# Kernel optimization log

Measured on AMD Instinct MI355X. Metric: run time of the kernel, lower is better.

Reference implementation:

```python
"""Hybrid bidirectional encoder trunk (DEPTH layers) applied to two request batches with shared weights.

Inputs:
  x_prompt (BATCH, SEQ, D_MODEL), x_sample (DEC_BATCH, DEC_SEQ, D_MODEL), plus per-layer stacked weights.
Outputs:
  (y_prompt (BATCH, SEQ, D_MODEL), y_sample (DEC_BATCH, DEC_SEQ, D_MODEL)).

Per layer (sandwich RMSNorm around every sub-layer):
  x += 0.5 * post(SwiGLU_1(pre(x)))                      # macaron half-step FFN
  x += post(Mix(pre(x)))                                 # parallel gated token mixers
  x += 0.5 * post(SwiGLU_2(pre(x)))                      # macaron half-step FFN
Mix(u): one combined input projection -> [A: GQA + qk-RMSNorm + 2-D axial rotary,
  B: 2-D neighbourhood attention with relative-position bias, C: bidirectional chunked GLA,
  per-branch sigmoid gates]; each branch projected to D_MODEL, gated sum, one output projection.
"""
import jax, jax.numpy as jnp
from jax import lax
import numpy as np

D_MODEL = 2048
BATCH = 16
SEQ = 2048
DEPTH = 4
DEC_BATCH = 8
DEC_SEQ = 2048

GRID_W = 64
HEAD_DIM = 128
A_Q = D_MODEL // 2
A_HEADS = A_Q // HEAD_DIM
A_KV_HEADS = A_HEADS // 4
A_GROUP = A_HEADS // A_KV_HEADS
A_KV = A_KV_HEADS * HEAD_DIM
ROPE_THETA = 10000.0
Q_BLOCK = 128
B_W = D_MODEL // 4
B_HEADS = B_W // HEAD_DIM
NA_ROWS = 8
NA_COLS = 16
C_V = D_MODEL // 4
C_HEADS = 4
C_DV = C_V // C_HEADS
C_DK = C_DV // 2
C_K = C_HEADS * C_DK
C_RANK = 16
C_TAU = 16.0
C_CHUNK = 64
D_FF = 5632
EPS = 1e-6
N_BRANCH = 3

SPLITS = (A_Q, A_KV, A_KV,
          B_W, B_W, B_W,
          C_K, C_K, C_V, C_V,
          C_RANK, C_RANK,
          D_MODEL, D_MODEL, D_MODEL)
N_IN = sum(SPLITS)
SPLIT_IDX = tuple(int(i) for i in np.cumsum(SPLITS)[:-1])


def rms_norm(x, gain):
    x32 = x.astype(jnp.float32)
    y = x32 * lax.rsqrt(jnp.mean(x32 * x32, axis=-1, keepdims=True) + EPS)
    return (y * gain.astype(jnp.float32)).astype(x.dtype)


def swiglu(x, w_in, w_out):
    g, u = jnp.split(x @ w_in, 2, axis=-1)
    return (jax.nn.silu(g) * u) @ w_out


def axial_rope(n_tok):
    t = jnp.arange(n_tok)
    pos_r = (t // GRID_W).astype(jnp.float32)
    pos_c = (t % GRID_W).astype(jnp.float32)
    half = HEAD_DIM // 2
    inv = ROPE_THETA ** (-jnp.arange(0, half, 2, dtype=jnp.float32) / half)
    ang = jnp.concatenate([pos_r[:, None] * inv, pos_c[:, None] * inv], axis=-1)
    return jnp.cos(ang), jnp.sin(ang)


def apply_rope(x, cos, sin):
    xp = x.astype(jnp.float32).reshape(*x.shape[:-1], HEAD_DIM // 2, 2)
    x1, x2 = xp[..., 0], xp[..., 1]
    c = cos[None, :, None, :]
    s = sin[None, :, None, :]
    out = jnp.stack([x1 * c - x2 * s, x1 * s + x2 * c], axis=-1)
    return out.reshape(x.shape).astype(x.dtype)


def mixer_a(q, k, v, qk_gain, cos, sin):
    bsz, n_tok, _ = q.shape
    q = q.reshape(bsz, n_tok, A_HEADS, HEAD_DIM)
    k = k.reshape(bsz, n_tok, A_KV_HEADS, HEAD_DIM)
    v = v.reshape(bsz, n_tok, A_KV_HEADS, HEAD_DIM)
    q = apply_rope(rms_norm(q, qk_gain[0]), cos, sin)
    k = apply_rope(rms_norm(k, qk_gain[1]), cos, sin)
    n_blk = n_tok // Q_BLOCK
    qb_all = q.reshape(bsz, n_blk, Q_BLOCK, A_KV_HEADS, A_GROUP, HEAD_DIM).transpose(1, 0, 2, 3, 4, 5)
    scale = HEAD_DIM ** -0.5

    def block(qb):
        s = jnp.einsum('bqkgd,bskd->bkgqs', qb, k, preferred_element_type=jnp.float32) * scale
        p = jax.nn.softmax(s, axis=-1).astype(v.dtype)
        return jnp.einsum('bkgqs,bskd->bqkgd', p, v)

    o = lax.map(block, qb_all)
    return o.transpose(1, 0, 2, 3, 4, 5).reshape(bsz, n_tok, A_Q)


def mixer_b(q, k, v, rpb):
    bsz, n_tok, _ = q.shape
    rows = n_tok // GRID_W
    wr = min(NA_ROWS, rows)
    q = q.reshape(bsz, rows, GRID_W, B_HEADS, HEAD_DIM) * (HEAD_DIM ** -0.5)
    k = k.reshape(bsz, rows, GRID_W, B_HEADS, HEAD_DIM)
    v = v.reshape(bsz, rows, GRID_W, B_HEADS, HEAD_DIM)
    cols = jnp.arange(GRID_W)
    col_start = jnp.clip(cols - NA_COLS // 2, 0, GRID_W - NA_COLS)
    col_idx = col_start[:, None] + jnp.arange(NA_COLS)[None, :]
    dc = col_idx - cols[:, None] + (NA_COLS - 1)

    def row_block(r):
        rs = jnp.clip(r - wr // 2, 0, rows - wr)
        kb = lax.dynamic_slice_in_dim(k, rs, wr, axis=1)
        vb = lax.dynamic_slice_in_dim(v, rs, wr, axis=1)
        kw = kb[:, :, col_idx]
        vw = vb[:, :, col_idx]
        dr = rs + jnp.arange(wr) - r + (NA_ROWS - 1)
        bias = rpb[:, dr[:, None, None], dc[None, :, :]]
        qr = lax.dynamic_index_in_dim(q, r, axis=1, keepdims=False)
        s = jnp.einsum('bqhd,bwqjhd->bhqwj', qr, kw, preferred_element_type=jnp.float32)
        s = s + bias.transpose(0, 2, 1, 3)[None].astype(jnp.float32)
        p = jax.nn.softmax(s.reshape(bsz, B_HEADS, GRID_W, wr * NA_COLS), axis=-1)
        p = p.reshape(bsz, B_HEADS, GRID_W, wr, NA_COLS).astype(v.dtype)
        return jnp.einsum('bhqwj,bwqjhd->bqhd', p, vw)

    o = lax.map(row_block, jnp.arange(rows))
    return o.transpose(1, 0, 2, 3, 4).reshape(bsz, n_tok, B_W)


def gla_scan(q, k, v, g):
    bsz, n_tok, n_h, dk = q.shape
    dv = v.shape[-1]
    n_ch = n_tok // C_CHUNK

    def to_chunks(t):
        return t.reshape(bsz, n_ch, C_CHUNK, n_h, t.shape[-1]).transpose(1, 0, 3, 2, 4)

    mask = jnp.tril(jnp.ones((C_CHUNK, C_CHUNK), dtype=bool))

    def step(state, inp):
        qi, ki, vi, gi = inp
        b = jnp.cumsum(gi, axis=-2)
        diff = b[:, :, :, None, :] - b[:, :, None, :, :]
        decay = jnp.exp(jnp.where(mask[:, :, None], diff, -jnp.inf))
        attn = jnp.einsum('bhid,bhjd,bhijd->bhij', qi, ki, decay)
        o = jnp.einsum('bhij,bhjv->bhiv', attn, vi) + jnp.einsum('bhid,bhdv->bhiv', qi * jnp.exp(b), state)
        b_last = b[:, :, -1:, :]
        state = jnp.exp(b_last[:, :, 0, :, None]) * state + jnp.einsum('bhjd,bhjv->bhdv', ki * jnp.exp(b_last - b), vi)
        return state, o

    state0 = jnp.zeros((bsz, n_h, dk, dv), jnp.float32)
    _, o = lax.scan(step, state0, (to_chunks(q), to_chunks(k), to_chunks(v), to_chunks(g)))
    return o.transpose(1, 0, 3, 2, 4).reshape(bsz, n_tok, n_h, dv)


def mixer_c(xq, xk, xv, xog, lr_f, lr_b, w_decay, b_decay, onorm):
    bsz, n_tok, _ = xq.shape
    f32 = jnp.float32
    q = xq.astype(f32).reshape(bsz, n_tok, C_HEADS, C_DK) * (C_DK ** -0.5)
    k = xk.astype(f32).reshape(bsz, n_tok, C_HEADS, C_DK)
    v = xv.astype(f32).reshape(bsz, n_tok, C_HEADS, C_DV)

    def log_decay(lr, w2, b2):
        z = lr.astype(f32) @ w2.astype(f32) + b2.astype(f32)
        return (jax.nn.log_sigmoid(z) / C_TAU).reshape(bsz, n_tok, C_HEADS, C_DK)

    g_f = log_decay(lr_f, w_decay[0], b_decay[0])
    g_b = log_decay(lr_b, w_decay[1], b_decay[1])
    flip = lambda t: jnp.flip(t, axis=1)
    o_f = gla_scan(q, k, v, g_f)
    o_b = flip(gla_scan(flip(q), flip(k), flip(v), flip(g_b)))
    o = rms_norm(o_f + o_b, onorm).reshape(bsz, n_tok, C_V)
    o = o * jax.nn.silu(xog.astype(f32))
    return o.astype(xq.dtype)


def token_mixing(u, w_in, gate_bias, qk_norm_a, rpb_b, w_decay_c, b_decay_c, onorm_c,
                 w_br_a, w_br_b, w_br_c, w_out, cos, sin):
    proj = u @ w_in
    (aq, ak, av, bq, bk, bv, cq, ck, cv, cog, clf, clb, ga, gb, gc) = jnp.split(proj, SPLIT_IDX, axis=-1)
    ya = mixer_a(aq, ak, av, qk_norm_a, cos, sin) @ w_br_a
    yb = mixer_b(bq, bk, bv, rpb_b) @ w_br_b
    yc = mixer_c(cq, ck, cv, cog, clf, clb, w_decay_c, b_decay_c, onorm_c) @ w_br_c
    merged = (jax.nn.sigmoid(ga + gate_bias[0]) * ya
              + jax.nn.sigmoid(gb + gate_bias[1]) * yb
              + jax.nn.sigmoid(gc + gate_bias[2]) * yc)
    return merged @ w_out


def trunk(x, norm_gains, w_in, gate_bias, qk_norm_a, rpb_b, w_decay_c, b_decay_c, onorm_c,
          w_br_a, w_br_b, w_br_c, w_out, w_ffn1_in, w_ffn1_out, w_ffn2_in, w_ffn2_out):
    cos, sin = axial_rope(x.shape[1])
    for l in range(DEPTH):
        ng = norm_gains[l]
        x = x + 0.5 * rms_norm(swiglu(rms_norm(x, ng[0]), w_ffn1_in[l], w_ffn1_out[l]), ng[1])
        mix = token_mixing(rms_norm(x, ng[2]), w_in[l], gate_bias[l], qk_norm_a[l], rpb_b[l],
                           w_decay_c[l], b_decay_c[l], onorm_c[l], w_br_a[l], w_br_b[l], w_br_c[l],
                           w_out[l], cos, sin)
        x = x + rms_norm(mix, ng[3])
        x = x + 0.5 * rms_norm(swiglu(rms_norm(x, ng[4]), w_ffn2_in[l], w_ffn2_out[l]), ng[5])
    return x


def setup_inputs(seed: int = 0) -> dict:
    key = jax.random.key(seed)
    ks = jax.random.split(key, 20)
    f32 = jnp.float32

    def dense(k, shape, fan_in):
        return jax.random.normal(k, shape, f32) * (fan_in ** -0.5)

    return {
        "x_prompt": jax.random.normal(ks[0], (BATCH, SEQ, D_MODEL), f32),
        "x_sample": jax.random.normal(ks[1], (DEC_BATCH, DEC_SEQ, D_MODEL), f32),
        "norm_gains": 1.0 + 0.02 * jax.random.normal(ks[2], (DEPTH, 6, D_MODEL), f32),
        "w_in": dense(ks[3], (DEPTH, D_MODEL, N_IN), D_MODEL),
        "gate_bias": 0.02 * jax.random.normal(ks[4], (DEPTH, N_BRANCH, D_MODEL), f32),
        "qk_norm_a": 1.0 + 0.02 * jax.random.normal(ks[5], (DEPTH, 2, HEAD_DIM), f32),
        "rpb_b": 0.1 * jax.random.normal(ks[6], (DEPTH, B_HEADS, 2 * NA_ROWS - 1, 2 * NA_COLS - 1), f32),
        "w_decay_c": dense(ks[7], (DEPTH, 2, C_RANK, C_K), C_RANK),
        "b_decay_c": 0.1 * jax.random.normal(ks[8], (DEPTH, 2, C_K), f32),
        "onorm_c": 1.0 + 0.02 * jax.random.normal(ks[9], (DEPTH, C_DV), f32),
        "w_br_a": dense(ks[10], (DEPTH, A_Q, D_MODEL), A_Q),
        "w_br_b": dense(ks[11], (DEPTH, B_W, D_MODEL), B_W),
        "w_br_c": dense(ks[12], (DEPTH, C_V, D_MODEL), C_V),
        "w_out": dense(ks[13], (DEPTH, D_MODEL, D_MODEL), D_MODEL),
        "w_ffn1_in": dense(ks[14], (DEPTH, D_MODEL, 2 * D_FF), D_MODEL),
        "w_ffn1_out": dense(ks[15], (DEPTH, D_FF, D_MODEL), D_FF),
        "w_ffn2_in": dense(ks[16], (DEPTH, D_MODEL, 2 * D_FF), D_MODEL),
        "w_ffn2_out": dense(ks[17], (DEPTH, D_FF, D_MODEL), D_FF),
    }


def reference(x_prompt, x_sample, norm_gains, w_in, gate_bias, qk_norm_a, rpb_b, w_decay_c, b_decay_c,
              onorm_c, w_br_a, w_br_b, w_br_c, w_out, w_ffn1_in, w_ffn1_out, w_ffn2_in, w_ffn2_out):
    y_prompt = trunk(x_prompt, norm_gains, w_in, gate_bias, qk_norm_a, rpb_b, w_decay_c, b_decay_c, onorm_c,
                     w_br_a, w_br_b, w_br_c, w_out, w_ffn1_in, w_ffn1_out, w_ffn2_in, w_ffn2_out)
    y_sample = trunk(x_sample, norm_gains, w_in, gate_bias, qk_norm_a, rpb_b, w_decay_c, b_decay_c, onorm_c,
                     w_br_a, w_br_b, w_br_c, w_out, w_ffn1_in, w_ffn1_out, w_ffn2_in, w_ffn2_out)
    return (y_prompt, y_sample)
```

## Files before the change

kernel.hip:

```cpp
#include <hip/hip_runtime.h>
#include <cstdio>
#include <cstdint>

#ifndef ONE_LAUNCH
#define ONE_LAUNCH 1
#endif
#ifndef WGM_FI
#define WGM_FI 4
#endif
#ifndef WGM_FO
#define WGM_FO 2
#endif
#ifndef WGM_M1
#define WGM_M1 4
#endif
#ifndef WGM_M45
#define WGM_M45 4
#endif
#ifndef ATT_DUP
#define ATT_DUP 0
#endif
#ifndef DUP_MASK
#define DUP_MASK 0u
#endif
#ifndef PHASE_MASK
#define PHASE_MASK 0xFFFFFFFFu
#endif

#define GAS __attribute__((address_space(1)))
#define LAS __attribute__((address_space(3)))
typedef unsigned short bf16_t;
typedef short bf16x8 __attribute__((ext_vector_type(8)));
typedef short s16x4 __attribute__((ext_vector_type(4)));
typedef float f32x4 __attribute__((ext_vector_type(4)));
typedef float f32x2 __attribute__((ext_vector_type(2)));
typedef float f32x16 __attribute__((ext_vector_type(16)));
typedef unsigned u32x4 __attribute__((ext_vector_type(4)));
typedef unsigned u32x2 __attribute__((ext_vector_type(2)));

constexpr int M = 49152;
constexpr int SEQ = 2048, NSEQ = 24;
constexpr int D = 2048, FF = 5632, DEPTH = 4;
constexpr int NPROJ = 4608;
constexpr int NGATE = 6144;
constexpr int NIN = 10784, NIN_PAD = 11008;
constexpr int C_AQ = 0, C_AK = 1024, C_AV = 1280, C_BQ = 1536, C_BK = 2048, C_BV = 2560, C_CQ = 3072, C_CK = 3328, C_CV = 3584, C_OG = 4096;
constexpr int C_OC = 3072;
constexpr float EPS = 1e-6f;

constexpr size_t MiB = 1u << 20;
constexpr size_t WS_CTL = 0, CTL_BYTES = 1 * MiB;
constexpr size_t WS_WIN = 2 * MiB;
constexpr size_t WS_WF1I = 45 * MiB;
constexpr size_t WS_WF1O = 89 * MiB;
constexpr size_t WS_WF2I = 111 * MiB;
constexpr size_t WS_WF2O = 155 * MiB;
constexpr size_t WS_WBRA = 177 * MiB;
constexpr size_t WS_WBRB = 181 * MiB;
constexpr size_t WS_WBRC = 183 * MiB;
constexpr size_t WS_WOUT = 185 * MiB;
constexpr size_t WS_XN = 193 * MiB;
constexpr size_t WS_BIG = 385 * MiB;
constexpr size_t WS_PROJ = WS_BIG;
constexpr size_t WS_GATES = WS_BIG + 432 * MiB;
constexpr size_t WS_LR = WS_BIG + 1008 * MiB;
constexpr size_t WS_H = WS_BIG;
constexpr size_t WS_Y = WS_BIG + 528 * MiB;
constexpr size_t WS_OFB = WS_BIG + 1014 * MiB;
constexpr size_t WS_OC = WS_OFB + 48 * MiB;
constexpr size_t WS_MG = WS_OFB + 96 * MiB;
constexpr size_t WS_RSTD = WS_MG + 192 * MiB;
constexpr size_t WS_OA = WS_RSTD + 1 * MiB;
constexpr size_t WS_END = WS_OA + 96 * MiB;
constexpr int CW_Q = 32768;
static_assert(WS_Y + (size_t)M * D * 4 <= WS_LR, "Y inside GATES region");
constexpr int CW_BAR = 4096;

__device__ __forceinline__ unsigned cvt_pk_bf16(float lo, float hi) { unsigned r; asm volatile("v_cvt_pk_bf16_f32 %0, %1, %2" : "=v"(r) : "v"(lo), "v"(hi)); return r; }
__device__ __forceinline__ float bflo(unsigned w) { return __uint_as_float(w << 16); }
__device__ __forceinline__ float bfhi(unsigned w) { return __uint_as_float(w & 0xffff0000u); }
__device__ __forceinline__ float bf2f(bf16_t v) { return __uint_as_float(((unsigned)v) << 16); }
__device__ __forceinline__ bf16_t f2bf(float f) { unsigned u = __float_as_uint(f); return (bf16_t)((u + 0x7fffu + ((u >> 16) & 1u)) >> 16); }
__device__ __forceinline__ float wave_sum(float v) {
#pragma unroll
    for (int o = 1; o < 64; o <<= 1) v += __shfl_xor(v, o);
    return v;
}
__device__ __forceinline__ float wave_max(float v) {
#pragma unroll
    for (int o = 1; o < 64; o <<= 1) v = fmaxf(v, __shfl_xor(v, o));
    return v;
}
__device__ __forceinline__ int opaque_tid() { int t = threadIdx.x; asm volatile("" : "+v"(t)); return t; }
__device__ __forceinline__ unsigned char* opq(unsigned char* p) { asm volatile("" : "+s"(p)); return p; }
__device__ __forceinline__ const float* lds_ptr(volatile LAS unsigned long long* tab, int i) { const unsigned long long v = tab[i];
    const unsigned lo = __builtin_amdgcn_readfirstlane((unsigned)v), hi = __builtin_amdgcn_readfirstlane((unsigned)(v >> 32)); return (const float*)(((unsigned long long)hi << 32) | lo); }
#define LDS_WAIT() asm volatile("s_waitcnt lgkmcnt(0)" ::: "memory")
#define VM_WAIT() asm volatile("s_waitcnt vmcnt(0)" ::: "memory")

namespace pg8 {
constexpr int BM = 256, BK = 64, HALF = 128, HTB = HALF * BK * 2, STAGE_BYTES = 8 * HTB, NXCD = 8;
__host__ __device__ __forceinline__ int lds_byte(int r, int c) { const int st = (r >> 4) * 2 + (c >> 5), rr = r & 15, cc = c & 31, ob = rr * 64 + cc * 2; return st * 1024 + (ob ^ (((ob >> 9) & 1) << 5)); }
__host__ __device__ __forceinline__ void stage_rc(int b, int& R, int& C) { const int st = b / 1024, sb = b % 1024, swz = sb ^ (((sb >> 9) & 1) << 5); R = (st >> 1) * 16 + swz / 64; C = (st & 1) * 32 + (swz % 64) / 2; }
__host__ __device__ __forceinline__ int perm32(int rho) { const int n = rho >> 4, i = rho & 15; return 8 * (i >> 2) + 4 * n + (i & 3); }

struct Unit { int pm, pn; };
struct Gemm { const bf16_t* A; const bf16_t* Bt; int M, N, K, lda; };

struct StaticOrder {
    int nM, nN, nwg, G, c, WGM;
    __host__ __device__ void init(int M_, int N_, int G_, int c_, int wgm_ = 4) { nM = M_ / BM; nN = N_ / BM; nwg = nM * nN; G = G_; c = c_; WGM = wgm_; }
    __host__ __device__ bool next(int i, Unit& u) const {
        const long L = (long)i * G + c; if (L >= nwg) return false;
        int wgid = (int)L; { const int q = nwg / NXCD, r = nwg % NXCD, xcd = wgid % NXCD, off = wgid / NXCD; wgid = (xcd < r ? xcd * (q + 1) : r * (q + 1) + (xcd - r) * q) + off; }
        const int nig = WGM * nN, gid = wgid / nig, fm = gid * WGM, gsz = (nM - fm) < WGM ? (nM - fm) : WGM;
        u.pm = fm + ((wgid % nig) % gsz); u.pn = (wgid % nig) / gsz; return true;
    }
    __device__ __forceinline__ void a_ready(const Unit&) const {}
    __device__ __forceinline__ void done(const Unit&) const {}
};

struct EpiF32 {
    static constexpr bool PERM = false, AFTER_DRAIN = false;
    float* C; int ldc;
    __device__ __forceinline__ void operator()(const f32x4 (&acc)[2][2][4][2], const Unit& u, int wr, int wc, int fr, int fq) const {
        const int row0 = u.pm * BM + wr * 64 + fr, col0 = u.pn * BM + wc * 32 + 4 * fq;
#pragma unroll
        for (int ai = 0; ai < 2; ++ai)
#pragma unroll
            for (int m = 0; m < 4; ++m) { float* rowp = C + (size_t)(row0 + ai * HALF + m * 16) * ldc + col0;
#pragma unroll
                for (int bj = 0; bj < 2; ++bj)
#pragma unroll
                    for (int n = 0; n < 2; ++n) *(f32x4*)(rowp + bj * HALF + n * 16) = acc[ai][bj][m][n]; }
    }
};
struct EpiBf16Plain {
    static constexpr bool PERM = true, AFTER_DRAIN = false;
    bf16_t* C; int ldc;
    __device__ __forceinline__ void operator()(const f32x4 (&acc)[2][2][4][2], const Unit& u, int wr, int wc, int fr, int fq) const {
        const int row0 = u.pm * BM + wr * 64 + fr, col0 = u.pn * BM + wc * 32 + 8 * fq;
#pragma unroll
        for (int ai = 0; ai < 2; ++ai)
#pragma unroll
            for (int m = 0; m < 4; ++m) { bf16_t* p = C + (size_t)(row0 + ai * HALF + m * 16) * ldc + col0;
#pragma unroll
                for (int bj = 0; bj < 2; ++bj) { const f32x4 v0 = acc[ai][bj][m][0], v1 = acc[ai][bj][m][1];
                    u32x4 w; w.x = cvt_pk_bf16(v0[0], v0[1]); w.y = cvt_pk_bf16(v0[2], v0[3]); w.z = cvt_pk_bf16(v1[0], v1[1]); w.w = cvt_pk_bf16(v1[2], v1[3]);
                    *(u32x4*)(p + bj * HALF) = w; } }
    }
};
__device__ __forceinline__ float silu_f(float g) { return g * __builtin_amdgcn_rcpf(1.0f + __builtin_amdgcn_exp2f(-1.4426950408889634f * g)); }
__device__ __forceinline__ float sigmoid_f(float g) { return __builtin_amdgcn_rcpf(1.0f + __builtin_amdgcn_exp2f(-1.4426950408889634f * g)); }
struct EpiSwiGLU {
    static constexpr bool PERM = true, AFTER_DRAIN = false;
    bf16_t* H; const float* rstd;
    __device__ __forceinline__ void operator()(const f32x4 (&acc)[2][2][4][2], const Unit& u, int wr, int wc, int fr, int fq) const {
        const int row0 = u.pm * BM + wr * 64 + fr, col0 = u.pn * HALF + wc * 32 + 8 * fq;
#pragma unroll
        for (int ai = 0; ai < 2; ++ai)
#pragma unroll
            for (int m = 0; m < 4; ++m) { bf16_t* p = H + (size_t)(row0 + ai * HALF + m * 16) * FF + col0; const float rs = rstd[row0 + ai * HALF + m * 16];
                const f32x4 g0 = acc[ai][0][m][0] * rs, g1 = acc[ai][0][m][1] * rs, u0 = acc[ai][1][m][0] * rs, u1 = acc[ai][1][m][1] * rs;
                u32x4 w; w.x = cvt_pk_bf16(silu_f(g0[0]) * u0[0], silu_f(g0[1]) * u0[1]); w.y = cvt_pk_bf16(silu_f(g0[2]) * u0[2], silu_f(g0[3]) * u0[3]);
                w.z = cvt_pk_bf16(silu_f(g1[0]) * u1[0], silu_f(g1[1]) * u1[1]); w.w = cvt_pk_bf16(silu_f(g1[2]) * u1[2], silu_f(g1[3]) * u1[3]);
                *(u32x4*)p = w; }
    }
};
struct EpiProj {
    static constexpr bool PERM = true, AFTER_DRAIN = false;
    bf16_t* PROJ; bf16_t* GATES; float* LR; const float* gbias; const float* rstd;
    __device__ __forceinline__ void operator()(const f32x4 (&acc)[2][2][4][2], const Unit& u, int wr, int wc, int fr, int fq) const {
        const int row0 = u.pm * BM + wr * 64 + fr;
        if (u.pn < 18) {
            const int col0 = u.pn * BM + wc * 32 + 8 * fq;
#pragma unroll
            for (int ai = 0; ai < 2; ++ai)
#pragma unroll
                for (int m = 0; m < 4; ++m) { bf16_t* p = PROJ + (size_t)(row0 + ai * HALF + m * 16) * NPROJ + col0; const float rs = rstd[row0 + ai * HALF + m * 16];
#pragma unroll
                    for (int bj = 0; bj < 2; ++bj) { const f32x4 v0 = acc[ai][bj][m][0] * rs, v1 = acc[ai][bj][m][1] * rs;
                        u32x4 w; w.x = cvt_pk_bf16(v0[0], v0[1]); w.y = cvt_pk_bf16(v0[2], v0[3]); w.z = cvt_pk_bf16(v1[0], v1[1]); w.w = cvt_pk_bf16(v1[2], v1[3]);
                        *(u32x4*)(p + bj * HALF) = w; } }
        } else if (u.pn < 42) {
            const int col0 = (u.pn - 18) * BM + wc * 32 + 8 * fq;
#pragma unroll
            for (int bj = 0; bj < 2; ++bj) {
                const f32x4 b0 = *(const f32x4*)(gbias + col0 + bj * HALF), b1 = *(const f32x4*)(gbias + col0 + bj * HALF + 4);
#pragma unroll
                for (int ai = 0; ai < 2; ++ai)
#pragma unroll
                    for (int m = 0; m < 4; ++m) { bf16_t* p = GATES + (size_t)(row0 + ai * HALF + m * 16) * NGATE + col0 + bj * HALF; const float rs = rstd[row0 + ai * HALF + m * 16];
                        const f32x4 v0 = acc[ai][bj][m][0] * rs + b0, v1 = acc[ai][bj][m][1] * rs + b1;
                        u32x4 w; w.x = cvt_pk_bf16(sigmoid_f(v0[0]), sigmoid_f(v0[1])); w.y = cvt_pk_bf16(sigmoid_f(v0[2]), sigmoid_f(v0[3]));
                        w.z = cvt_pk_bf16(sigmoid_f(v1[0]), sigmoid_f(v1[1])); w.w = cvt_pk_bf16(sigmoid_f(v1[2]), sigmoid_f(v1[3]));
                        *(u32x4*)p = w; }
                asm volatile("" ::: "memory"); }
        } else {
            if (wc == 0) {
#pragma unroll
                for (int ai = 0; ai < 2; ++ai)
#pragma unroll
                    for (int m = 0; m < 4; ++m) { float* p = LR + (size_t)(row0 + ai * HALF + m * 16) * 32 + 8 * fq; const float rs = rstd[row0 + ai * HALF + m * 16];
                        *(f32x4*)p = acc[ai][0][m][0] * rs; *(f32x4*)(p + 4) = acc[ai][0][m][1] * rs; }
            }
        }
    }
};
template <bool FIRST> struct EpiMerge {
    static constexpr bool PERM = true, AFTER_DRAIN = false;
    const bf16_t* G; bf16_t* MG;
    __device__ __forceinline__ void operator()(const f32x4 (&acc)[2][2][4][2], const Unit& u, int wr, int wc, int fr, int fq) const {
        const int row0 = u.pm * BM + wr * 64 + fr, col0 = u.pn * BM + wc * 32 + 8 * fq;
#pragma unroll
        for (int ai = 0; ai < 2; ++ai)
#pragma unroll
            for (int m = 0; m < 4; ++m) { const size_t r = (size_t)(row0 + ai * HALF + m * 16);
#pragma unroll
                for (int bj = 0; bj < 2; ++bj) { const u32x4 g = *(const u32x4*)(G + r * NGATE + col0 + bj * HALF);
                    const f32x4 v0 = acc[ai][bj][m][0], v1 = acc[ai][bj][m][1];
                    float o[8] = { bflo(g.x) * v0[0], bfhi(g.x) * v0[1], bflo(g.y) * v0[2], bfhi(g.y) * v0[3], bflo(g.z) * v1[0], bfhi(g.z) * v1[1], bflo(g.w) * v1[2], bfhi(g.w) * v1[3] };
                    bf16_t* p = MG + r * D + col0 + bj * HALF;
                    if (!FIRST) { const u32x4 old = *(const u32x4*)p;
                        o[0] += bflo(old.x); o[1] += bfhi(old.x); o[2] += bflo(old.y); o[3] += bfhi(old.y); o[4] += bflo(old.z); o[5] += bfhi(old.z); o[6] += bflo(old.w); o[7] += bfhi(old.w); }
                    u32x4 w; w.x = cvt_pk_bf16(o[0], o[1]); w.y = cvt_pk_bf16(o[2], o[3]); w.z = cvt_pk_bf16(o[4], o[5]); w.w = cvt_pk_bf16(o[6], o[7]);
                    *(u32x4*)p = w; }
                asm volatile("" ::: "memory"); }
    }
};

template <class Epi, class Sched, bool ALIGN_EPI = false, bool SP2 = false>
__device__ __forceinline__ void gemm_phase(LAS unsigned char* lds, const Gemm g, const Sched& S, const Epi& E) {
    const int tid = opaque_tid(), wid = __builtin_amdgcn_readfirstlane(tid >> 6), lane = tid & 63, wr = wid >> 2, wc = wid & 3, fr = lane & 15, fq = lane >> 4;
    const int K = g.K, nt = K / BK, lda = g.lda;
    unsigned voffA[2], voffB[2];
#pragma unroll
    for (int i = 0; i < 2; ++i) { int R, C; stage_rc(tid * 16 + i * 8192, R, C); const int Rb = Epi::PERM ? ((R & ~31) + perm32(R & 31)) : R;
        voffA[i] = (unsigned)(R * lda + C) * 2u; voffB[i] = (unsigned)(Rb * K + C) * 2u; }
    const unsigned kstep = (unsigned)(BK * 2);
    const unsigned hstepA = (unsigned)HALF * (unsigned)lda * 2u, hstepB = (unsigned)HALF * (unsigned)K * 2u;
    const unsigned tstepA = 2u * hstepA, tstepB = 2u * hstepB;
    const unsigned ldsw = (unsigned)wid * 1024u;
    const int aoff = lds_byte(wr * 64 + fr, fq * 8), boff = lds_byte(wc * 32 + fr, fq * 8);
    const char* const baseA = (const char*)g.A; const char* const baseB = (const char*)g.Bt;
#define PG8_SA(b, h) (((b) * 2 + (h)) * HTB)
#define PG8_SB(b, h) ((4 + (b) * 2 + (h)) * HTB)
#define PG8_STAGE(bufoff, gbase, goff, voff) do { _Pragma("unroll") for (int _i = 0; _i < 2; ++_i) \
        __builtin_amdgcn_global_load_lds((const unsigned*)((gbase) + (size_t)(unsigned)((goff) + (voff)[_i])), (LAS unsigned*)(lds + (bufoff) + ldsw + _i * 8192), 16, 0, 0); } while (0)
#define PG8_LDA(dst, b, h) do { _Pragma("unroll") for (int m = 0; m < 4; ++m) _Pragma("unroll") for (int k = 0; k < 2; ++k) dst[m][k] = *(const LAS bf16x8*)(lds + PG8_SA(b, h) + aoff + m * 2048 + k * 1024); } while (0)
#define PG8_LDB(dst, b, h) do { _Pragma("unroll") for (int n = 0; n < 2; ++n) _Pragma("unroll") for (int k = 0; k < 2; ++k) dst[n][k] = *(const LAS bf16x8*)(lds + PG8_SB(b, h) + boff + n * 2048 + k * 1024); } while (0)
#define PG8_MMA(ai, bj, At, Bt) do { __builtin_amdgcn_s_setprio(1); _Pragma("unroll") for (int m = 0; m < 4; ++m) _Pragma("unroll") for (int n = 0; n < 2; ++n) _Pragma("unroll") for (int k = 0; k < 2; ++k) \
        acc[ai][bj][m][n] = __builtin_amdgcn_mfma_f32_16x16x32_bf16(Bt[n][k], At[m][k], acc[ai][bj][m][n], 0, 0, 0); __builtin_amdgcn_s_setprio(0); } while (0)
#define PG8_WAIT_V(n) asm volatile("s_waitcnt vmcnt(" #n ")" ::: "memory")
#define PG8_WAIT_L(n) asm volatile("s_waitcnt lgkmcnt(" #n ")" ::: "memory")
#define PG8_BAR __builtin_amdgcn_s_barrier()
#define PG8_SCHED __builtin_amdgcn_sched_barrier(0)
    Unit cur, nxt; int ui = 0;
    if (!S.next(0, cur)) return;
    f32x4 acc[2][2][4][2];
#pragma unroll
    for (int a = 0; a < 2; ++a)
#pragma unroll
        for (int b = 0; b < 2; ++b)
#pragma unroll
            for (int m = 0; m < 4; ++m)
#pragma unroll
                for (int n = 0; n < 2; ++n) acc[a][b][m][n] = (f32x4){0.f, 0.f, 0.f, 0.f};
    bf16x8 At[4][2], B0[2][2], B1[2][2];
    unsigned cA = (unsigned)cur.pm * tstepA, cB = (unsigned)cur.pn * tstepB;
    S.a_ready(cur);
    if constexpr (SP2) {
        PG8_STAGE(PG8_SB(0, 0), baseB, cB, voffB); PG8_STAGE(PG8_SB(0, 1), baseB, cB + hstepB, voffB); PG8_STAGE(PG8_SA(0, 0), baseA, cA, voffA); PG8_STAGE(PG8_SA(0, 1), baseA, cA + hstepA, voffA);
        if (wr == 1) PG8_BAR;
        PG8_WAIT_V(2); PG8_BAR;
        PG8_STAGE(PG8_SB(1, 0), baseB, cB + kstep, voffB); PG8_STAGE(PG8_SA(1, 0), baseA, cA + kstep, voffA); PG8_STAGE(PG8_SB(1, 1), baseB, cB + hstepB + kstep, voffB);
        PG8_WAIT_V(6); PG8_BAR;
    } else {
        PG8_STAGE(PG8_SB(0, 0), baseB, cB, voffB); PG8_STAGE(PG8_SA(0, 0), baseA, cA, voffA); PG8_STAGE(PG8_SB(0, 1), baseB, cB + hstepB, voffB); PG8_STAGE(PG8_SA(0, 1), baseA, cA + hstepA, voffA);
        if (wr == 1) PG8_BAR;
        PG8_WAIT_V(4); PG8_BAR;
        PG8_STAGE(PG8_SB(1, 0), baseB, cB + kstep, voffB); PG8_STAGE(PG8_SA(1, 0), baseA, cA + kstep, voffA); PG8_STAGE(PG8_SB(1, 1), baseB, cB + hstepB + kstep, voffB);
        PG8_WAIT_V(6); PG8_BAR;
    }
    for (;;) {
        const bool has_next = S.next(ui + 1, nxt);
        const unsigned nA = has_next ? (unsigned)nxt.pm * tstepA : cA, nB = has_next ? (unsigned)nxt.pn * tstepB : cB;
        for (int t = 0; t < nt; t += 2) {
            const bool last = (t == nt - 2);
            const unsigned a1 = cA + (unsigned)(t + 1) * kstep;
            const unsigned a2 = last ? nA : cA + (unsigned)(t + 2) * kstep, b2 = last ? nB : cB + (unsigned)(t + 2) * kstep;
            const unsigned a3 = a2 + kstep, b3 = b2 + kstep;
            if (last && has_next) S.a_ready(nxt);
            if constexpr (SP2) {
            PG8_LDB(B0, 0, 0); PG8_LDB(B1, 0, 1); PG8_SCHED; PG8_LDA(At, 0, 0); PG8_STAGE(PG8_SA(1, 1), baseA, a1 + hstepA, voffA);
            PG8_WAIT_V(8); PG8_WAIT_L(0); PG8_BAR; PG8_MMA(0, 0, At, B0); PG8_MMA(0, 1, At, B1); PG8_BAR; PG8_SCHED;
            PG8_LDA(At, 0, 1); PG8_STAGE(PG8_SB(0, 0), baseB, b2, voffB); PG8_STAGE(PG8_SB(0, 1), baseB, b2 + hstepB, voffB); PG8_STAGE(PG8_SA(0, 0), baseA, a2, voffA);
            PG8_WAIT_V(8); PG8_WAIT_L(0); PG8_BAR; PG8_MMA(1, 0, At, B0); PG8_MMA(1, 1, At, B1); PG8_BAR; PG8_SCHED;
            PG8_LDB(B0, 1, 0); PG8_LDB(B1, 1, 1); PG8_SCHED; PG8_LDA(At, 1, 0); PG8_STAGE(PG8_SA(0, 1), baseA, a2 + hstepA, voffA);
            PG8_WAIT_V(8); PG8_WAIT_L(0); PG8_BAR; PG8_MMA(0, 0, At, B0); PG8_MMA(0, 1, At, B1); PG8_BAR; PG8_SCHED;
            PG8_LDA(At, 1, 1); PG8_STAGE(PG8_SB(1, 0), baseB, b3, voffB); PG8_STAGE(PG8_SB(1, 1), baseB, b3 + hstepB, voffB); PG8_STAGE(PG8_SA(1, 0), baseA, a3, voffA);
            PG8_WAIT_V(8); PG8_WAIT_L(0); PG8_BAR; PG8_MMA(1, 0, At, B0); PG8_MMA(1, 1, At, B1); PG8_BAR; PG8_SCHED;
            } else {
            PG8_LDB(B0, 0, 0); PG8_SCHED; PG8_LDA(At, 0, 0); PG8_STAGE(PG8_SA(1, 1), baseA, a1 + hstepA, voffA);
            PG8_WAIT_L(8); PG8_BAR; PG8_WAIT_L(0); PG8_MMA(0, 0, At, B0); PG8_BAR; PG8_SCHED;
            PG8_LDB(B1, 0, 1); PG8_STAGE(PG8_SB(0, 0), baseB, b2, voffB);
            PG8_BAR; PG8_WAIT_L(0); PG8_MMA(0, 1, At, B1); PG8_BAR;
            PG8_LDA(At, 0, 1); PG8_STAGE(PG8_SA(0, 0), baseA, a2, voffA);
            PG8_BAR; PG8_WAIT_L(0); PG8_MMA(1, 0, At, B0); PG8_BAR; PG8_SCHED;
            PG8_STAGE(PG8_SB(0, 1), baseB, b2 + hstepB, voffB);
            PG8_WAIT_V(6); PG8_BAR; PG8_MMA(1, 1, At, B1); PG8_BAR;
            PG8_LDB(B0, 1, 0); PG8_SCHED; PG8_LDA(At, 1, 0); PG8_STAGE(PG8_SA(0, 1), baseA, a2 + hstepA, voffA);
            PG8_WAIT_L(8); PG8_BAR; PG8_WAIT_L(0); PG8_MMA(0, 0, At, B0); PG8_BAR; PG8_SCHED;
            PG8_LDB(B1, 1, 1); PG8_STAGE(PG8_SB(1, 0), baseB, b3, voffB);
            PG8_BAR; PG8_WAIT_L(0); PG8_MMA(0, 1, At, B1); PG8_BAR;
            PG8_LDA(At, 1, 1); PG8_STAGE(PG8_SA(1, 0), baseA, a3, voffA);
            PG8_BAR; PG8_WAIT_L(0); PG8_MMA(1, 0, At, B0); PG8_BAR; PG8_SCHED;
            PG8_STAGE(PG8_SB(1, 1), baseB, b3 + hstepB, voffB);
            PG8_WAIT_V(6); PG8_BAR; PG8_MMA(1, 1, At, B1); PG8_BAR;
            }
        }
        if constexpr (ALIGN_EPI) { if (wr == 0) PG8_BAR; }
        if constexpr (!Epi::AFTER_DRAIN) { E(acc, cur, wr, wc, fr, fq); S.done(cur); }
        if (!has_next) break;
#pragma unroll
        for (int a = 0; a < 2; ++a)
#pragma unroll
            for (int b = 0; b < 2; ++b)
#pragma unroll
                for (int m = 0; m < 4; ++m)
#pragma unroll
                    for (int n = 0; n < 2; ++n) acc[a][b][m][n] = (f32x4){0.f, 0.f, 0.f, 0.f};
        cur = nxt; cA = nA; cB = nB; ++ui;
        if constexpr (ALIGN_EPI) { if (wr == 1) PG8_BAR; }
    }
    PG8_WAIT_V(0);
    if constexpr (!ALIGN_EPI) { if (wr == 0) PG8_BAR; }
    PG8_BAR;
#undef PG8_SA
#undef PG8_SB
#undef PG8_STAGE
#undef PG8_LDA
#undef PG8_LDB
#undef PG8_MMA
#undef PG8_WAIT_V
#undef PG8_WAIT_L
#undef PG8_BAR
#undef PG8_SCHED
}
}

namespace att {
constexpr int DH = 128, NW = 8, QBLK = 32, KVBLK = 64;
constexpr float SCALE = 0.088388347648318440f;
constexpr float THR = 8.f;
constexpr int LD = NPROJ, LDO = 1024;
constexpr size_t SHM_V = KVBLK * DH * 2, SHM_K = KVBLK * DH * 2, SHM_ATTN = 2 * SHM_V + 2 * SHM_K + NW * 64 * 4;
#define KSWZ(row, colB) ((row) * 256 + ((colB) ^ (((row) & 7) << 4)))
#define SBAR() __builtin_amdgcn_sched_barrier(0)
__device__ __forceinline__ int crow(int r, int hi) { return (r & 3) + 8 * (r >> 2) + 4 * hi; }
__device__ __forceinline__ void partialSM(f32x16& p0, f32x16& p1, float& m_reg, float& mn, float& alpha) {
  constexpr float C = SCALE * 1.4426950408889634f;
  float pmax = p0[0];
#pragma unroll
  for (int r = 1; r < 16; ++r) pmax = fmaxf(pmax, p0[r]);
#pragma unroll
  for (int r = 0; r < 16; ++r) pmax = fmaxf(pmax, p1[r]);
  { auto rr = __builtin_amdgcn_permlane32_swap(__float_as_uint(pmax), __float_as_uint(pmax), false, false);
    pmax = fmaxf(__uint_as_float(rr[0]), __uint_as_float(rr[1])); }
  if (__builtin_expect(__all(pmax - m_reg <= THR / SCALE), 1)) { mn = m_reg; alpha = 1.f; }
  else { mn = fmaxf(m_reg, pmax); alpha = __builtin_amdgcn_exp2f((m_reg - mn) * C); m_reg = mn; }
  float mnC = -mn * C;
#pragma unroll
  for (int r = 0; r < 16; ++r) p0[r] = fmaf(p0[r], C, mnC);
#pragma unroll
  for (int r = 0; r < 16; ++r) p1[r] = fmaf(p1[r], C, mnC);
#pragma unroll
  for (int r = 0; r < 16; ++r) p0[r] = __builtin_amdgcn_exp2f(p0[r]);
}
__device__ __forceinline__ void finishSM(f32x16& p0, f32x16& p1, float alpha, float& l_reg, bf16x8& pa0, bf16x8& pa1, bf16x8& pa2, bf16x8& pa3) {
#pragma unroll
  for (int r = 0; r < 16; ++r) p1[r] = __builtin_amdgcn_exp2f(p1[r]);
  float ps = 0;
#pragma unroll
  for (int r = 0; r < 16; ++r) ps += p0[r];
#pragma unroll
  for (int r = 0; r < 16; ++r) ps += p1[r];
  { auto rr = __builtin_amdgcn_permlane32_swap(__float_as_uint(ps), __float_as_uint(ps), false, false);
    ps = __uint_as_float(rr[0]) + __uint_as_float(rr[1]); }
  l_reg = l_reg * alpha + ps;
#define PK4(P, BASE, OUT) do { unsigned a0 = cvt_pk_bf16(P[BASE + 0], P[BASE + 1]), a1 = cvt_pk_bf16(P[BASE + 2], P[BASE + 3]);   \
    unsigned b0 = cvt_pk_bf16(P[BASE + 4], P[BASE + 5]), b1 = cvt_pk_bf16(P[BASE + 6], P[BASE + 7]);                              \
    auto r0 = __builtin_amdgcn_permlane32_swap(a0, b0, false, false); auto r1 = __builtin_amdgcn_permlane32_swap(a1, b1, false, false); \
    u32x4 w = {r0[0], r1[0], r0[1], r1[1]}; OUT = *reinterpret_cast<bf16x8*>(&w); } while (0)
  PK4(p0, 0, pa0); PK4(p0, 8, pa1); PK4(p1, 0, pa2); PK4(p1, 8, pa3);
#undef PK4
}
__device__ __forceinline__ void qkt(f32x16& p0, f32x16& p1, const bf16_t* Ks, const bf16x8* qr, int r32, int hi) {
  p0 = f32x16{}; p1 = f32x16{};
#pragma unroll
  for (int d0 = 0; d0 < 8; ++d0) { int cb = (d0 * 16 + hi * 8) * 2;
    bf16x8 b0 = *reinterpret_cast<const bf16x8*>((const char*)Ks + KSWZ(r32, cb));
    bf16x8 b1 = *reinterpret_cast<const bf16x8*>((const char*)Ks + KSWZ(32 + r32, cb));
    p0 = __builtin_amdgcn_mfma_f32_32x32x16_bf16(b0, qr[d0], p0, 0, 0, 0);
    p1 = __builtin_amdgcn_mfma_f32_32x32x16_bf16(b1, qr[d0], p1, 0, 0, 0); }
}
__device__ __forceinline__ int v_st(int k, int c) { const int kk = (k & ~0xC) | ((k & 4) << 1) | ((k & 8) >> 1); return ((kk >> 3) * 4 + (c >> 5)) * 512 + ((kk & 7) * 32 + (c & 31)) * 2; }
__device__ __forceinline__ int v_rd_base(int lane) { return ((lane & 3) << 3) | (((lane >> 2) & 3) << 6) | (((lane >> 4) & 1) << 5) | (((lane >> 5) & 1) << 8); }
constexpr int v_rd_off(int d0, int ks, int half) { return d0 * 512 + ks * 4096 + half * 2048; }
template <int OFF> __device__ __forceinline__ s16x4 tr_read(int vb) {
  s16x4 r; asm volatile("ds_read_b64_tr_b16 %0, %1 offset:%2" : "=&v"(r) : "v"(vb), "i"(OFF) : "memory"); return r;
}
template <int D0> __device__ __forceinline__ void pv_one(f32x16& od, int vb, bf16x8 pa0, bf16x8 pa1, bf16x8 pa2, bf16x8 pa3) {
  const s16x4 l0 = tr_read<v_rd_off(D0, 0, 0)>(vb), h0 = tr_read<v_rd_off(D0, 0, 1)>(vb), l1 = tr_read<v_rd_off(D0, 1, 0)>(vb), h1 = tr_read<v_rd_off(D0, 1, 1)>(vb);
  const s16x4 l2 = tr_read<v_rd_off(D0, 2, 0)>(vb), h2 = tr_read<v_rd_off(D0, 2, 1)>(vb), l3 = tr_read<v_rd_off(D0, 3, 0)>(vb), h3 = tr_read<v_rd_off(D0, 3, 1)>(vb);
  asm volatile("s_waitcnt lgkmcnt(0)" ::: "memory"); SBAR();
#define PK(L, H) (bf16x8){L[0], L[1], L[2], L[3], H[0], H[1], H[2], H[3]}
  od = __builtin_amdgcn_mfma_f32_32x32x16_bf16(pa0, PK(l0, h0), od, 0, 0, 0);
  od = __builtin_amdgcn_mfma_f32_32x32x16_bf16(pa1, PK(l1, h1), od, 0, 0, 0);
  od = __builtin_amdgcn_mfma_f32_32x32x16_bf16(pa2, PK(l2, h2), od, 0, 0, 0);
  od = __builtin_amdgcn_mfma_f32_32x32x16_bf16(pa3, PK(l3, h3), od, 0, 0, 0);
#undef PK
}
__device__ __forceinline__ void pv_d0(f32x16* o, int vb, bf16x8 pa0, bf16x8 pa1, bf16x8 pa2, bf16x8 pa3) {
  pv_one<0>(o[0], vb, pa0, pa1, pa2, pa3); pv_one<1>(o[1], vb, pa0, pa1, pa2, pa3); pv_one<2>(o[2], vb, pa0, pa1, pa2, pa3); pv_one<3>(o[3], vb, pa0, pa1, pa2, pa3);
}
__device__ __forceinline__ void attn_dense_body(const bf16_t* Qb, const bf16_t* __restrict__ Kh, const bf16_t* __restrict__ Vh, bf16_t* Ob, int seq, char* lds) {
  const int tid = opaque_tid(), wid = tid >> 6, lane = tid & 63, r32 = lane & 31, hi = lane >> 5;
  bf16_t* V_lds = (bf16_t*)lds; bf16_t* K_lds = (bf16_t*)(lds + 2 * SHM_V);
  float* ws = (float*)(lds + 2 * SHM_V + 2 * SHM_K) + wid * 64; float* li_l = ws; float* al_l = ws + 32;
  float m_reg = -1e30f, l_reg = 0; f32x16 o[4] = {}; bf16x8 qr[8];
  const bf16_t* Qw = Qb + (long)(wid * QBLK + r32) * LD + hi * 8;
#pragma unroll
  for (int d0 = 0; d0 < 8; ++d0) qr[d0] = *reinterpret_cast<const bf16x8*>(Qw + d0 * 16);
  const int sr = tid >> 4, sc = (tid & 15) * 8, vst0 = v_st(sr, sc), vst1 = v_st(32 + sr, sc);
  const int vb0 = (int)(uintptr_t)V_lds + v_rd_base(lane);
  struct { bf16x8 vs0, vs1, ks0, ks1; } sr_[1];
#define SLOAD(i, k0) do { sr_[i].vs0 = *reinterpret_cast<const bf16x8*>(&Vh[(long)((k0) + sr) * LD + sc]); sr_[i].vs1 = *reinterpret_cast<const bf16x8*>(&Vh[(long)((k0) + 32 + sr) * LD + sc]); \
    sr_[i].ks0 = *reinterpret_cast<const bf16x8*>(&Kh[(long)((k0) + sr) * LD + sc]); sr_[i].ks1 = *reinterpret_cast<const bf16x8*>(&Kh[(long)((k0) + 32 + sr) * LD + sc]); } while (0)
#define SWRITE(b, i) do { *(bf16x8*)((char*)V_lds + (b) * SHM_V + vst0) = sr_[i].vs0;          \
    *(bf16x8*)((char*)V_lds + (b) * SHM_V + vst1) = sr_[i].vs1; int kc = sc * 2;               \
    *(bf16x8*)((char*)K_lds + (b) * SHM_K + KSWZ(sr, kc)) = sr_[i].ks0;                       \
    *(bf16x8*)((char*)K_lds + (b) * SHM_K + KSWZ(32 + sr, kc)) = sr_[i].ks1; } while (0)
#define SWAIT() asm volatile("s_waitcnt vmcnt(0)" ::: "memory")
#define RESC(a) do { if (__any((a) < 1.f)) { if (hi == 0) al_l[r32] = (a); asm volatile("s_waitcnt lgkmcnt(0)" ::: "memory"); \
    _Pragma("unroll") for (int d = 0; d < 4; ++d) _Pragma("unroll") for (int r = 0; r < 16; ++r) o[d][r] *= al_l[crow(r, hi)]; } } while (0)
  f32x16 pA0, pA1, pB0, pB1; float mnA, mnB, alA, alB; bf16x8 pa0, pa1, pa2, pa3; const int NT = seq / KVBLK;
  constexpr int SE = 0, SO = 0;
  SLOAD(SE, 0); asm volatile("s_waitcnt vmcnt(0)" ::: "memory"); SWRITE(0, SE); __syncthreads();
  qkt(pA0, pA1, K_lds, qr, r32, hi); partialSM(pA0, pA1, m_reg, mnA, alA);
  SLOAD(SO, KVBLK);
  SWAIT(); SWRITE(1, SO); __syncthreads();
  for (int j = 1; j + 1 < NT; j += 2) {
    SBAR(); qkt(pB0, pB1, (bf16_t*)((char*)K_lds + SHM_K), qr, r32, hi);
    finishSM(pA0, pA1, alA, l_reg, pa0, pa1, pa2, pa3); SBAR();
    SLOAD(SO, (j + 1) * KVBLK); SBAR();
    pv_d0(o, vb0, pa0, pa1, pa2, pa3); partialSM(pB0, pB1, m_reg, mnB, alB);
    __syncthreads(); SWAIT(); SWRITE(0, SE);
    RESC(alB); __syncthreads();
    SBAR(); qkt(pA0, pA1, K_lds, qr, r32, hi);
    finishSM(pB0, pB1, alB, l_reg, pa0, pa1, pa2, pa3); SBAR();
    SLOAD(SE, (j + 2) * KVBLK); SBAR();
    pv_d0(o, vb0 + (int)SHM_V, pa0, pa1, pa2, pa3); partialSM(pA0, pA1, m_reg, mnA, alA);
    __syncthreads(); SWAIT(); SWRITE(1, SO);
    RESC(alA); __syncthreads();
  }
  SBAR(); qkt(pB0, pB1, (bf16_t*)((char*)K_lds + SHM_K), qr, r32, hi);
  finishSM(pA0, pA1, alA, l_reg, pa0, pa1, pa2, pa3); SBAR();
  pv_d0(o, vb0, pa0, pa1, pa2, pa3); partialSM(pB0, pB1, m_reg, mnB, alB);
  __syncthreads(); RESC(alB);
  finishSM(pB0, pB1, alB, l_reg, pa0, pa1, pa2, pa3); SBAR();
  pv_d0(o, vb0 + (int)SHM_V, pa0, pa1, pa2, pa3);
  if (hi == 0) li_l[r32] = l_reg; asm volatile("s_waitcnt lgkmcnt(0)" ::: "memory");
  float rli[16];
#pragma unroll
  for (int r = 0; r < 16; ++r) rli[r] = __builtin_amdgcn_rcpf(li_l[crow(r, hi)]);
  bf16_t* Ow = Ob + (long)(wid * QBLK) * LDO;
#pragma unroll
  for (int r = 0; r < 16; ++r) { int orow = crow(r, hi);
#pragma unroll
    for (int d0 = 0; d0 < 4; ++d0) Ow[(long)orow * LDO + d0 * 32 + r32] = f2bf(o[d0][r] * rli[r]); }
  __syncthreads();
#undef SLOAD
#undef SWRITE
#undef SWAIT
#undef RESC
}
}

constexpr int RING_BYTES = 131072;
constexpr int LDSCTL_OFF = RING_BYTES, MISC_OFF = LDSCTL_OFF + 320, PTAB_OFF = LDSCTL_OFF + 1024;
constexpr int LDS_BYTES = 147456;

#define XB_TMO      128
#define XB_XCNT(j)  (256  + 64 * (j))
#define XB_XSUB(j)  (1280 + 64 * (j))
#define XB_XGEN(j)  (2304 + 64 * (j))
#define XB_TOP      3328
#define XB_TOPGEN   3392
#define XCD_BAR_WORDS 3456
#define XB_SPIN_CAP (1u << 22)
__device__ __forceinline__ unsigned xb_ld(unsigned* p)              { return __hip_atomic_load(p, __ATOMIC_RELAXED, __HIP_MEMORY_SCOPE_AGENT); }
__device__ __forceinline__ unsigned xb_add(unsigned* p, unsigned v) { return __hip_atomic_fetch_add(p, v, __ATOMIC_RELAXED, __HIP_MEMORY_SCOPE_AGENT); }
__device__ __forceinline__ unsigned xb_xcc_id() { return (unsigned)__builtin_amdgcn_s_getreg((3 << 11) | 20) & 0xFu; }
#define XB_SPIN(cond, bar) do { unsigned _sp = 0; while (cond) { __builtin_amdgcn_s_sleep(1); \
    if ((++_sp & 255u) == 0u) { if (xb_ld(&(bar)[XB_TMO])) break; if (_sp > XB_SPIN_CAP) { atomicAdd(&(bar)[XB_TMO], 1u); break; } } } } while (0)
struct XcdBarrier { unsigned* bar; unsigned x; volatile LAS unsigned* st; };
__device__ __forceinline__ XcdBarrier xcd_barrier_post(unsigned* bar, volatile LAS unsigned* st) {
    XcdBarrier b; b.bar = bar; b.x = xb_xcc_id(); b.st = st;
    if (threadIdx.x == 0) (void)xb_add(&bar[XB_XCNT(b.x)], 1u);
    return b;
}
__device__ __forceinline__ void xcd_barrier_complete(unsigned* bar, unsigned x, unsigned& nloc, unsigned& nx) {
    const unsigned G = gridDim.x * gridDim.y * gridDim.z;
    unsigned sum, cnt, mine, sp = 0u;
    for (;;) {
        sum = 0u; cnt = 0u;
        for (unsigned j = 0; j < 16; ++j) { const unsigned c = xb_ld(&bar[XB_XCNT(j)]); sum += c; cnt += (c > 0u) ? 1u : 0u; }
        mine = xb_ld(&bar[XB_XCNT(x)]);
        if (sum == G) break;
        __builtin_amdgcn_s_sleep(1);
        if ((++sp & 255u) == 0u) { if (xb_ld(&bar[XB_TMO])) break; if (sp > XB_SPIN_CAP) { atomicAdd(&bar[XB_TMO], 1u); break; } }
    }
    nloc = mine > 0u ? mine : 1u; nx = cnt > 0u ? cnt : 1u;
}
__device__ __forceinline__ XcdBarrier xcd_barrier_setup(unsigned* bar, volatile LAS unsigned* st) {
    XcdBarrier b = xcd_barrier_post(bar, st);
    if (threadIdx.x == 0) { unsigned nloc, nx; xcd_barrier_complete(bar, b.x, nloc, nx); st[0] = nloc; st[1] = nx; }
    __syncthreads();
    return b;
}
__device__ __forceinline__ void xcd_barrier(const XcdBarrier& b) {
    asm volatile("s_waitcnt vmcnt(0)" ::: "memory");
    __syncthreads();
    if (threadIdx.x == 0) {
        unsigned* bar = b.bar; unsigned bx = b.x;
        asm volatile("" : "+s"(bar), "+s"(bx));
        __builtin_amdgcn_s_waitcnt(0);
        const unsigned nloc = b.st[0], nx = b.st[1];
        const unsigned old = xb_add(&bar[XB_XSUB(bx)], 1u);
        const unsigned gen = old / nloc;
        if (old + 1u == (gen + 1u) * nloc) {
            __builtin_amdgcn_fence(__ATOMIC_RELEASE, "agent");
            asm volatile("s_waitcnt vmcnt(0)" ::: "memory");
            const unsigned og = xb_add(&bar[XB_TOP], 1u);
            const unsigned tg = og / nx;
            if (og + 1u == (tg + 1u) * nx) xb_add(&bar[XB_TOPGEN], 1u);
            else XB_SPIN(xb_ld(&bar[XB_TOPGEN]) == tg, bar);
            __builtin_amdgcn_fence(__ATOMIC_ACQUIRE, "agent");
            xb_add(&bar[XB_XGEN(bx)], 1u);
            asm volatile("s_waitcnt vmcnt(0)" ::: "memory");
        } else {
            XB_SPIN(xb_ld(&bar[XB_XGEN(bx)]) == gen, bar);
            __builtin_amdgcn_fence(__ATOMIC_ACQUIRE, "agent");
            asm volatile("s_waitcnt vmcnt(0)" ::: "memory");
        }
    }
    __syncthreads();
}

__device__ __forceinline__ void transpose_item(const float* W, int ldw, int K, int k0, int srccol0, bf16_t* WT, int dstrow0, LAS float* scr, int lane, const float* kgain = nullptr) {
    constexpr int P = 36;
    const int n4 = (lane & 7) * 4, kr = lane >> 3;
    f32x4 v[8];
    if (srccol0 >= 0) {
#pragma unroll
        for (int i = 0; i < 8; ++i) v[i] = *(const f32x4*)(W + (size_t)(k0 + 8 * i + kr) * ldw + srccol0 + n4);
        if (kgain) {
#pragma unroll
            for (int i = 0; i < 8; ++i) v[i] = v[i] * kgain[k0 + 8 * i + kr];
        }
    } else {
#pragma unroll
        for (int i = 0; i < 8; ++i) v[i] = (f32x4){0.f, 0.f, 0.f, 0.f};
    }
#pragma unroll
    for (int i = 0; i < 8; ++i) *(LAS f32x4*)(scr + (8 * i + kr) * P + n4) = v[i];
    LDS_WAIT(); asm volatile("" ::: "memory");
    const int c = lane & 7;
#pragma unroll
    for (int j = 0; j < 4; ++j) { const int n = (lane >> 3) + 8 * j; const LAS float* s = scr + (8 * c) * P + n;
        u32x4 o; o.x = cvt_pk_bf16(s[0 * P], s[1 * P]); o.y = cvt_pk_bf16(s[2 * P], s[3 * P]); o.z = cvt_pk_bf16(s[4 * P], s[5 * P]); o.w = cvt_pk_bf16(s[6 * P], s[7 * P]);
        *(u32x4*)(WT + (size_t)(dstrow0 + n) * K + k0 + 8 * c) = o; }
    LDS_WAIT(); asm volatile("" ::: "memory");
}
struct LayerW { const float *w_in, *w_bra, *w_brb, *w_brc, *w_out, *f1i, *f1o, *f2i, *f2o, *ng; };
__device__ __forceinline__ void phase_weights(const LayerW& w, unsigned char* ws, LAS unsigned char* lds, int gw, int NGW, int wave, int lane) {
    LAS float* scr = (LAS float*)(lds + wave * 16384);
    constexpr int I_IN = (NIN_PAD / 32) * (D / 64);
    constexpr int I_FI = (2 * FF / 32) * (D / 64);
    constexpr int I_FO = (D / 32) * (FF / 64);
    constexpr int I_BA = (D / 32) * (1024 / 64);
    constexpr int I_BB = (D / 32) * (512 / 64);
    constexpr int I_WO = (D / 32) * (D / 64);
    constexpr int NITEMS = I_IN + 2 * I_FI + 2 * I_FO + I_BA + 2 * I_BB + I_WO;
    for (int it = gw; it < NITEMS; it += NGW) {
        int r = it;
        if (r < I_IN) { const int nb = r % (NIN_PAD / 32), kb = r / (NIN_PAD / 32); const int d0 = nb * 32;
            const int src = d0 < 4608 ? d0 : (d0 < 10752 ? d0 + 32 : (d0 < 10784 ? 4608 + (d0 - 10752) : -1));
            transpose_item(w.w_in, NIN, D, kb * 64, src, (bf16_t*)(ws + WS_WIN), d0, scr, lane, w.ng + 2 * D); continue; } r -= I_IN;
        if (r < 2 * I_FI) { const int which = r / I_FI; r -= which * I_FI; const int nb = r % (2 * FF / 32), kb = r / (2 * FF / 32); const int d0 = nb * 32;
            const int t = d0 >> 8, within = d0 & 255; const int src = within < 128 ? 128 * t + within : FF + 128 * t + (within - 128);
            transpose_item(which ? w.f2i : w.f1i, 2 * FF, D, kb * 64, src, (bf16_t*)(ws + (which ? WS_WF2I : WS_WF1I)), d0, scr, lane, w.ng + (which ? 4 * D : 0)); continue; } r -= 2 * I_FI;
        if (r < 2 * I_FO) { const int which = r / I_FO; r -= which * I_FO; const int nb = r % (D / 32), kb = r / (D / 32);
            transpose_item(which ? w.f2o : w.f1o, D, FF, kb * 64, nb * 32, (bf16_t*)(ws + (which ? WS_WF2O : WS_WF1O)), nb * 32, scr, lane); continue; } r -= 2 * I_FO;
        if (r < I_BA) { const int nb = r % (D / 32), kb = r / (D / 32);
            transpose_item(w.w_bra, D, 1024, kb * 64, nb * 32, (bf16_t*)(ws + WS_WBRA), nb * 32, scr, lane); continue; } r -= I_BA;
        if (r < 2 * I_BB) { const int which = r / I_BB; r -= which * I_BB; const int nb = r % (D / 32), kb = r / (D / 32);
            transpose_item(which ? w.w_brc : w.w_brb, D, 512, kb * 64, nb * 32, (bf16_t*)(ws + (which ? WS_WBRC : WS_WBRB)), nb * 32, scr, lane); continue; } r -= 2 * I_BB;
        { const int nb = r % (D / 32), kb = r / (D / 32);
            transpose_item(w.w_out, D, D, kb * 64, nb * 32, (bf16_t*)(ws + WS_WOUT), nb * 32, scr, lane); }
    }
}
__device__ __forceinline__ void phase_norm(bf16_t* XB, const bf16_t* Y, float* RSTD, float* OUT, const float* gpost, float coef, int gw, int NGW, int lane) {
    for (int m = gw; m < M; m += NGW) {
        const u32x2* xr = (const u32x2*)(XB + (size_t)m * D) + lane; const u32x2* yr = (const u32x2*)(Y + (size_t)m * D) + lane;
        f32x4 x[8], y[8]; float s = 0.f;
#pragma unroll
        for (int j = 0; j < 8; ++j) { const u32x2 t = yr[64 * j], q = xr[64 * j]; y[j] = (f32x4){bflo(t.x), bfhi(t.x), bflo(t.y), bfhi(t.y)}; x[j] = (f32x4){bflo(q.x), bfhi(q.x), bflo(q.y), bfhi(q.y)};
            s += (y[j].x * y[j].x + y[j].y * y[j].y) + (y[j].z * y[j].z + y[j].w * y[j].w); }
        const float rstd = coef * (1.0f / sqrtf(wave_sum(s) * (1.0f / D) + EPS));
        float s2 = 0.f;
#pragma unroll
        for (int j = 0; j < 8; ++j) { const f32x4 g = ((const f32x4*)gpost)[lane + 64 * j]; x[j] = x[j] + y[j] * g * rstd; s2 += (x[j].x * x[j].x + x[j].y * x[j].y) + (x[j].z * x[j].z + x[j].w * x[j].w); }
        if (OUT) { f32x4* xo = (f32x4*)(OUT + (size_t)m * D) + lane;
#pragma unroll
            for (int j = 0; j < 8; ++j) xo[64 * j] = x[j];
        } else {
            u32x2* o8 = (u32x2*)(XB + (size_t)m * D) + lane;
#pragma unroll
            for (int j = 0; j < 8; ++j) { u32x2 w; w.x = cvt_pk_bf16(x[j].x, x[j].y); w.y = cvt_pk_bf16(x[j].z, x[j].w); o8[64 * j] = w; }
            const float r2 = 1.0f / sqrtf(wave_sum(s2) * (1.0f / D) + EPS);
            if (lane == 0) RSTD[m] = r2;
        }
    }
}
__device__ __forceinline__ void phase_prep(bf16_t* PROJ, const float* qk_gain  , LAS unsigned char* lds, int gw, int NGW, int tid, int lane) {
    LAS f32x2* cs = (LAS f32x2*)lds;
    for (int i = tid; i < 2048; i += 512) { const int pos = i >> 5, mi = i & 31; const float inv = powf(10000.0f, -(float)mi / 32.0f); float s, c; sincosf((float)pos * inv, &s, &c); cs[i] = (f32x2){c, s}; }
    __syncthreads();
    const float gq0 = qk_gain[2 * lane], gq1 = qk_gain[2 * lane + 1], gk0 = qk_gain[128 + 2 * lane], gk1 = qk_gain[128 + 2 * lane + 1];
    for (int m = gw; m < M; m += NGW) {
        const int t = m & (SEQ - 1), pr = t >> 6, pc = t & 63;
        const f32x2 c_s = cs[((lane < 32) ? pr : pc) * 32 + (lane & 31)];
        unsigned* row = (unsigned*)(PROJ + (size_t)m * NPROJ);
        unsigned v[10];
#pragma unroll
        for (int h = 0; h < 10; ++h) v[h] = row[h * 64 + lane];
#pragma unroll
        for (int h = 0; h < 10; ++h) {
            const float x1 = bflo(v[h]), x2 = bfhi(v[h]);
            const float rstd = 1.0f / sqrtf(wave_sum(x1 * x1 + x2 * x2) * (1.0f / 128.0f) + EPS);
            const float n1 = x1 * rstd * (h < 8 ? gq0 : gk0), n2 = x2 * rstd * (h < 8 ? gq1 : gk1);
            row[h * 64 + lane] = cvt_pk_bf16(n1 * c_s.x - n2 * c_s.y, n1 * c_s.y + n2 * c_s.x);
        }
    }
    __syncthreads();
}
__device__ __forceinline__ void tr_pair(unsigned base, int pitch, int row0, int col0, int lane, s16x4& lo, s16x4& hi) {
    const int g = lane >> 4, i = lane & 15;
    const unsigned addr = base + (unsigned)((row0 + 4 * g + (i >> 2)) * pitch + (col0 + 4 * (i & 3)) * 2);
    asm volatile("ds_read_b64_tr_b16 %0, %1" : "=&v"(lo) : "v"(addr) : "memory");
    asm volatile("ds_read_b64_tr_b16 %0, %1" : "=&v"(hi) : "v"(addr + (unsigned)(16 * pitch)) : "memory");
}
#define TR_JOIN(L, H) ((bf16x8){L[0], L[1], L[2], L[3], H[0], H[1], H[2], H[3]})
__device__ __forceinline__ bf16x8 pack8(const float* x) { u32x4 w; w.x = cvt_pk_bf16(x[0], x[1]); w.y = cvt_pk_bf16(x[2], x[3]); w.z = cvt_pk_bf16(x[4], x[5]); w.w = cvt_pk_bf16(x[6], x[7]); return *reinterpret_cast<bf16x8*>(&w); }
__device__ __forceinline__ void na_unit(bf16_t* PROJ, LAS unsigned char* lds, int u) {
    const int tid = opaque_tid(), lane = tid & 63, w = __builtin_amdgcn_readfirstlane(tid >> 6);
    constexpr int PV = 272, O_V = 0, O_RPB = 2 * 64 * PV;
    LAS float* rpbs = (LAS float*)(lds + O_RPB);
    const unsigned lbase = (unsigned)(uintptr_t)lds;
    const int ib = w & 3, vh = w >> 2;
    {
        int lane_o = lane; asm volatile("" : "+v"(lane_o));
        const int g = lane_o >> 4, li = lane_o & 15;
        const int r = u & 31, h = (u >> 5) & 3, b = u >> 7;
        const int rs = min(max(r - 4, 0), 24);
        const int c = 16 * ib + li, cs0 = min(max(c - 8, 0), 48);
        const size_t tq = (size_t)b * SEQ + r * 64 + c;
        bf16x8 qf[4];
#pragma unroll
        for (int ks = 0; ks < 4; ++ks) qf[ks] = *(const bf16x8*)(PROJ + tq * NPROJ + C_BQ + h * 128 + 32 * ks + 8 * g);
        int jbv[4], dcv[4];
#pragma unroll
        for (int rr = 0; rr < 4; ++rr) { const int km = 4 * g + rr; jbv[rr] = (cs0 + 15 - km) >> 4; dcv[rr] = 16 * jbv[rr] + km - c + 15; }
        f32x4 o[4];
#pragma unroll
        for (int vt = 0; vt < 4; ++vt) o[vt] = (f32x4){0.f, 0.f, 0.f, 0.f};
        float m_run = -1e30f, l_run = 0.f;
        const int sr = tid >> 4, sc = (tid & 15) * 8;
        const int jlo = ib > 1 ? ib - 1 : 0, jhi = ib < 2 ? ib + 1 : 3;
        bf16x8 kf[4][4], vr0, vr1;
#define NA_LOADK(kr_) do { const size_t kt_ = (size_t)b * SEQ + (size_t)(rs + (kr_)) * 64; \
            _Pragma("unroll") for (int jb = 0; jb < 4; ++jb) if (jb >= jlo && jb <= jhi) { const bf16_t* kp = PROJ + (kt_ + 16 * jb + li) * NPROJ + C_BK + h * 128 + 8 * g; \
                _Pragma("unroll") for (int ks = 0; ks < 4; ++ks) kf[jb][ks] = *(const bf16x8*)(kp + 32 * ks); } } while (0)
#define NA_LOADV(kr_) do { const size_t kt_ = (size_t)b * SEQ + (size_t)(rs + (kr_)) * 64; \
            vr0 = *(const bf16x8*)(PROJ + (kt_ + sr) * NPROJ + C_BV + h * 128 + sc); vr1 = *(const bf16x8*)(PROJ + (kt_ + sr + 32) * NPROJ + C_BV + h * 128 + sc); } while (0)
        NA_LOADV(0); NA_LOADK(0);
        for (int kr = 0; kr < 8; ++kr) {
            *(LAS bf16x8*)(lds + O_V + (kr & 1) * 64 * PV + sr * PV + sc * 2) = vr0; *(LAS bf16x8*)(lds + O_V + (kr & 1) * 64 * PV + (sr + 32) * PV + sc * 2) = vr1;
            if (kr + 1 < 8) NA_LOADV(kr + 1);
            f32x4 s[4];
#pragma unroll
            for (int jb = 0; jb < 4; ++jb) { s[jb] = (f32x4){0.f, 0.f, 0.f, 0.f};
                if (jb >= jlo && jb <= jhi) {
#pragma unroll
                    for (int ks = 0; ks < 4; ++ks) s[jb] = __builtin_amdgcn_mfma_f32_16x16x32_bf16(kf[jb][ks], qf[ks], s[jb], 0, 0, 0); } }
            if (kr + 1 < 8) NA_LOADK(kr + 1);
            const int dr = rs + kr - r + 7;
            float mx = -1e30f;
#pragma unroll
            for (int rr = 0; rr < 4; ++rr) { const float bias = rpbs[(h * 15 + dr) * 31 + dcv[rr]];
#pragma unroll
                for (int jb = 0; jb < 4; ++jb) { const float v = (jb == jbv[rr]) ? s[jb][rr] * 0.088388347648318440f + bias : -1e30f; s[jb][rr] = v; mx = fmaxf(mx, v); } }
            mx = fmaxf(mx, __shfl_xor(mx, 16)); mx = fmaxf(mx, __shfl_xor(mx, 32));
            const float m_new = fmaxf(m_run, mx), alpha = __expf(m_run - m_new);
            m_run = m_new;
            float ps = 0.f;
#pragma unroll
            for (int jb = 0; jb < 4; ++jb)
#pragma unroll
                for (int rr = 0; rr < 4; ++rr) { const float p = (jb == jbv[rr]) ? __expf(s[jb][rr] - m_new) : 0.f; s[jb][rr] = p; ps += p; }
            l_run = l_run * alpha + ps;
            bf16x8 pfr[2];
#pragma unroll
            for (int ss = 0; ss < 2; ++ss) { const float t[8] = {s[2 * ss][0], s[2 * ss][1], s[2 * ss][2], s[2 * ss][3], s[2 * ss + 1][0], s[2 * ss + 1][1], s[2 * ss + 1][2], s[2 * ss + 1][3]}; pfr[ss] = pack8(t); }
            __syncthreads();
            s16x4 vl[4][2], vhh[4][2];
            {
                const unsigned vbase = lbase + O_V + (unsigned)((kr & 1) * 64 * PV + (4 * g + (li >> 2)) * PV + (64 * vh + 4 * (li & 3)) * 2);
                asm volatile("ds_read_b64_tr_b16 %0, %16 offset:0\n\t"
                         "ds_read_b64_tr_b16 %1, %16 offset:4352\n\t"
                         "ds_read_b64_tr_b16 %2, %16 offset:8704\n\t"
                         "ds_read_b64_tr_b16 %3, %16 offset:13056\n\t"
                         "ds_read_b64_tr_b16 %4, %16 offset:32\n\t"
                         "ds_read_b64_tr_b16 %5, %16 offset:4384\n\t"
                         "ds_read_b64_tr_b16 %6, %16 offset:8736\n\t"
                         "ds_read_b64_tr_b16 %7, %16 offset:13088\n\t"
                         "ds_read_b64_tr_b16 %8, %16 offset:64\n\t"
                         "ds_read_b64_tr_b16 %9, %16 offset:4416\n\t"
                         "ds_read_b64_tr_b16 %10, %16 offset:8768\n\t"
                         "ds_read_b64_tr_b16 %11, %16 offset:13120\n\t"
                         "ds_read_b64_tr_b16 %12, %16 offset:96\n\t"
                         "ds_read_b64_tr_b16 %13, %16 offset:4448\n\t"
                         "ds_read_b64_tr_b16 %14, %16 offset:8800\n\t"
                         "ds_read_b64_tr_b16 %15, %16 offset:13152\n\t"
                         "s_waitcnt lgkmcnt(0)"
                         : "=&v"(vl[0][0]), "=&v"(vhh[0][0]), "=&v"(vl[0][1]), "=&v"(vhh[0][1]), "=&v"(vl[1][0]), "=&v"(vhh[1][0]), "=&v"(vl[1][1]), "=&v"(vhh[1][1]), "=&v"(vl[2][0]), "=&v"(vhh[2][0]), "=&v"(vl[2][1]), "=&v"(vhh[2][1]), "=&v"(vl[3][0]), "=&v"(vhh[3][0]), "=&v"(vl[3][1]), "=&v"(vhh[3][1])
                         : "v"(vbase) : "memory");
            }
            __builtin_amdgcn_sched_barrier(0);
#pragma unroll
            for (int vt = 0; vt < 4; ++vt) { o[vt] = o[vt] * alpha;
#pragma unroll
                for (int ss = 0; ss < 2; ++ss) o[vt] = __builtin_amdgcn_mfma_f32_16x16x32_bf16(TR_JOIN(vl[vt][ss], vhh[vt][ss]), pfr[ss], o[vt], 0, 0, 0); }
        }
#undef NA_LOADK
#undef NA_LOADV
        l_run += __shfl_xor(l_run, 16); l_run += __shfl_xor(l_run, 32);
        const float inv = 1.0f / l_run;
#pragma unroll
        for (int vt = 0; vt < 4; ++vt) { u32x2 ov; ov.x = cvt_pk_bf16(o[vt].x * inv, o[vt].y * inv); ov.y = cvt_pk_bf16(o[vt].z * inv, o[vt].w * inv);
            *(u32x2*)(PROJ + tq * NPROJ + C_BQ + h * 128 + 64 * vh + 16 * vt + 4 * g) = ov; }
        __syncthreads();
    }
}
__device__ __forceinline__ void na_load_bias(const float* rpb, LAS unsigned char* lds) {
    const int tid = opaque_tid(); LAS float* rpbs = (LAS float*)(lds + 2 * 64 * 272);
    __syncthreads();
    for (int i = tid; i < 4 * 15 * 31; i += 512) rpbs[i] = rpb[i];
    __syncthreads();
}
__device__ __forceinline__ float logsig16(float z) { return (fminf(z, 0.f) - __logf(1.0f + __expf(-fabsf(z)))) * (1.0f / 16.0f); }
__device__ __forceinline__ void gla_seq_unit(const bf16_t* PROJ, const float* LR, const float* w_decay  , const float* b_decay  , bf16_t* OFB, bf16_t* OC, const float* onorm,
                                             LAS unsigned char* lds, int b, int h) {
    const int tid = opaque_tid(), lane = tid & 63, w = __builtin_amdgcn_readfirstlane(tid >> 6);
    constexpr int P64 = 144, PV = 272;
    constexpr int O_Q = 0, O_K = 9216, O_KH = 18432, O_V = 27648, O_S = 45056, O_DEC = 63488, O_W2 = 63744;
    const unsigned lbase = (unsigned)(uintptr_t)lds;
    const int ib = w & 3, vh = w >> 2, g = lane >> 4, li = lane & 15;
    LAS float* w2s = (LAS float*)(lds + O_W2);
    LAS float* gns = (LAS float*)(lds + 68608);
    __syncthreads(); if (tid < 128) gns[tid] = onorm[tid];
    LAS float* red = (LAS float*)(lds + 68096);
  for (int dir = 0; dir < 2; ++dir) {
    __syncthreads();
    for (int i = tid; i < 16 * 64; i += 512) w2s[i] = w_decay[dir * 4096 + (i >> 6) * 256 + h * 64 + (i & 63)];
    if (tid < 64) w2s[1024 + tid] = b_decay[dir * 256 + h * 64 + tid];
    for (int i = tid; i < 128 * 72 / 2; i += 512) ((LAS unsigned*)(lds + O_S))[i] = 0u;
    f32x4 S[4];
#pragma unroll
    for (int vt = 0; vt < 4; ++vt) S[vt] = (f32x4){0.f, 0.f, 0.f, 0.f};
    const int dcol = 8 * w;
    const int sr = tid >> 4, sc = (tid & 15) * 8;
    f32x4 lr4[4]; u32x4 qraw, kraw; bf16x8 vst0, vst1;
    u32x2 ofr[4], ogr[4];
#define GLA_LOAD_O(cc_) do { const int c_ = 31 - (cc_); const size_t mi_ = (size_t)b * SEQ + c_ * 64 + 16 * ib + li; \
        _Pragma("unroll") for (int vt = 0; vt < 4; ++vt) { ofr[vt] = *(const u32x2*)(OFB + mi_ * 512 + h * 128 + 64 * vh + 16 * vt + 4 * g); ogr[vt] = *(const u32x2*)(PROJ + mi_ * NPROJ + C_OG + h * 128 + 64 * vh + 16 * vt + 4 * g); } } while (0)
#define GLA_LOAD(cc_) do { const int c_ = dir ? 31 - (cc_) : (cc_); const size_t m0_ = (size_t)b * SEQ + c_ * 64, m_ = m0_ + lane; \
        _Pragma("unroll") for (int j = 0; j < 4; ++j) lr4[j] = ((const f32x4*)(LR + m_ * 32 + dir * 16))[j]; \
        qraw = *(const u32x4*)(PROJ + m_ * NPROJ + C_CQ + h * 64 + dcol); kraw = *(const u32x4*)(PROJ + m_ * NPROJ + C_CK + h * 64 + dcol); \
        vst0 = *(const bf16x8*)(PROJ + (m0_ + sr) * NPROJ + C_CV + h * 128 + sc); vst1 = *(const bf16x8*)(PROJ + (m0_ + sr + 32) * NPROJ + C_CV + h * 128 + sc); } while (0)
#pragma unroll
    for (int vt = 0; vt < 4; ++vt) { ofr[vt] = (u32x2){0u, 0u}; ogr[vt] = (u32x2){0u, 0u}; }
    GLA_LOAD(0);
    if (dir) GLA_LOAD_O(0);
    __syncthreads();
    for (int cc = 0; cc < 32; ++cc) {
        const int c = dir ? 31 - cc : cc; const size_t m0 = (size_t)b * SEQ + c * 64;
        {
            f32x4 z0 = *(const LAS f32x4*)(w2s + 1024 + dcol), z1 = *(const LAS f32x4*)(w2s + 1024 + dcol + 4);
#pragma unroll
            for (int j = 0; j < 4; ++j)
#pragma unroll
                for (int rr = 0; rr < 4; ++rr) { const int r = 4 * j + rr; z0 = z0 + *(const LAS f32x4*)(w2s + r * 64 + dcol) * lr4[j][rr]; z1 = z1 + *(const LAS f32x4*)(w2s + r * 64 + dcol + 4) * lr4[j][rr]; }
            float bs[8];
#pragma unroll
            for (int e = 0; e < 4; ++e) { bs[e] = logsig16(z0[e]); bs[4 + e] = logsig16(z1[e]); }
            if (dir == 0) {
#pragma unroll
                for (int off = 1; off < 64; off <<= 1)
#pragma unroll
                    for (int e = 0; e < 8; ++e) { const float t = __shfl_up(bs[e], off); if (lane >= off) bs[e] += t; }
            } else {
#pragma unroll
                for (int off = 1; off < 64; off <<= 1)
#pragma unroll
                    for (int e = 0; e < 8; ++e) { const float t = __shfl_down(bs[e], off); if (lane + off < 64) bs[e] += t; }
            }
            const float q[8] = {bflo(qraw.x), bfhi(qraw.x), bflo(qraw.y), bfhi(qraw.y), bflo(qraw.z), bfhi(qraw.z), bflo(qraw.w), bfhi(qraw.w)};
            const float k[8] = {bflo(kraw.x), bfhi(kraw.x), bflo(kraw.y), bfhi(kraw.y), bflo(kraw.z), bfhi(kraw.z), bflo(kraw.w), bfhi(kraw.w)};
            float qt[8], kt[8], kh[8], dc[8];
#pragma unroll
            for (int e = 0; e < 8; ++e) { const float be = __shfl(bs[e], dir ? 0 : 63);
                qt[e] = q[e] * 0.125f * __expf(bs[e]); kt[e] = k[e] * __expf(-bs[e]); kh[e] = k[e] * __expf(be - bs[e]); dc[e] = __expf(be); }
            *(LAS bf16x8*)(lds + O_Q + lane * P64 + 16 * w) = pack8(qt); *(LAS bf16x8*)(lds + O_K + lane * P64 + 16 * w) = pack8(kt); *(LAS bf16x8*)(lds + O_KH + lane * P64 + 16 * w) = pack8(kh);
            if (lane == 0) { *(LAS f32x4*)(lds + O_DEC + 4 * dcol) = (f32x4){dc[0], dc[1], dc[2], dc[3]}; *(LAS f32x4*)(lds + O_DEC + 4 * dcol + 16) = (f32x4){dc[4], dc[5], dc[6], dc[7]}; }
            *(LAS bf16x8*)(lds + O_V + sr * PV + sc * 2) = vst0; *(LAS bf16x8*)(lds + O_V + (sr + 32) * PV + sc * 2) = vst1;
        }
        __syncthreads();
        if (cc + 1 < 32) GLA_LOAD(cc + 1);
        const size_t mi = m0 + 16 * ib + li; f32x4 oo[4]; float ss = 0.f;
        {
            bf16x8 qF[2];
#pragma unroll
            for (int ks = 0; ks < 2; ++ks) qF[ks] = *(const LAS bf16x8*)(lds + O_Q + (16 * ib + li) * P64 + (32 * ks + 8 * g) * 2);
            f32x4 P[4];
#pragma unroll
            for (int jb = 0; jb < 4; ++jb) {
                f32x4 a = {0.f, 0.f, 0.f, 0.f};
                const bool need = dir ? (jb >= ib) : (jb <= ib);
                if (need) {
#pragma unroll
                    for (int ks = 0; ks < 2; ++ks) a = __builtin_amdgcn_mfma_f32_16x16x32_bf16(*(const LAS bf16x8*)(lds + O_K + (16 * jb + li) * P64 + (32 * ks + 8 * g) * 2), qF[ks], a, 0, 0, 0); }
#pragma unroll
                for (int r = 0; r < 4; ++r) { const int jl = 4 * g + r;
                    const bool keep = (jb == ib) ? (dir ? (jl >= li) : (jl <= li)) : need;
                    P[jb][r] = keep ? a[r] : 0.f; }
            }
            bf16x8 pfr[2];
#pragma unroll
            for (int s = 0; s < 2; ++s) { const float t[8] = {P[2 * s][0], P[2 * s][1], P[2 * s][2], P[2 * s][3], P[2 * s + 1][0], P[2 * s + 1][1], P[2 * s + 1][2], P[2 * s + 1][3]}; pfr[s] = pack8(t); }
            s16x4 vl[4][2], vhh[4][2], kl[2], kh2[2];
            {
                const unsigned vbase = lbase + O_V + (unsigned)((4 * g + (li >> 2)) * PV + (64 * vh + 4 * (li & 3)) * 2);
                const unsigned kbase = lbase + O_KH + (unsigned)((4 * g + (li >> 2)) * P64 + (16 * ib + 4 * (li & 3)) * 2);
                asm volatile("ds_read_b64_tr_b16 %0, %20 offset:0\n\t"
                         "ds_read_b64_tr_b16 %1, %20 offset:4352\n\t"
                         "ds_read_b64_tr_b16 %2, %20 offset:8704\n\t"
                         "ds_read_b64_tr_b16 %3, %20 offset:13056\n\t"
                         "ds_read_b64_tr_b16 %4, %20 offset:32\n\t"
                         "ds_read_b64_tr_b16 %5, %20 offset:4384\n\t"
                         "ds_read_b64_tr_b16 %6, %20 offset:8736\n\t"
                         "ds_read_b64_tr_b16 %7, %20 offset:13088\n\t"
                         "ds_read_b64_tr_b16 %8, %20 offset:64\n\t"
                         "ds_read_b64_tr_b16 %9, %20 offset:4416\n\t"
                         "ds_read_b64_tr_b16 %10, %20 offset:8768\n\t"
                         "ds_read_b64_tr_b16 %11, %20 offset:13120\n\t"
                         "ds_read_b64_tr_b16 %12, %20 offset:96\n\t"
                         "ds_read_b64_tr_b16 %13, %20 offset:4448\n\t"
                         "ds_read_b64_tr_b16 %14, %20 offset:8800\n\t"
                         "ds_read_b64_tr_b16 %15, %20 offset:13152\n\t"
                         "ds_read_b64_tr_b16 %16, %21 offset:0\n\t"
                         "ds_read_b64_tr_b16 %17, %21 offset:2304\n\t"
                         "ds_read_b64_tr_b16 %18, %21 offset:4608\n\t"
                         "ds_read_b64_tr_b16 %19, %21 offset:6912\n\t"
                         "s_waitcnt lgkmcnt(0)"
                         : "=&v"(vl[0][0]), "=&v"(vhh[0][0]), "=&v"(vl[0][1]), "=&v"(vhh[0][1]), "=&v"(vl[1][0]), "=&v"(vhh[1][0]), "=&v"(vl[1][1]), "=&v"(vhh[1][1]), "=&v"(vl[2][0]), "=&v"(vhh[2][0]), "=&v"(vl[2][1]), "=&v"(vhh[2][1]), "=&v"(vl[3][0]), "=&v"(vhh[3][0]), "=&v"(vl[3][1]), "=&v"(vhh[3][1]), "=&v"(kl[0]), "=&v"(kh2[0]), "=&v"(kl[1]), "=&v"(kh2[1])
                         : "v"(vbase), "v"(kbase) : "memory");
            }
            bf16x8 sfr[4][2];
#pragma unroll
            for (int vt = 0; vt < 4; ++vt)
#pragma unroll
                for (int ks = 0; ks < 2; ++ks) sfr[vt][ks] = *(const LAS bf16x8*)(lds + O_S + (64 * vh + 16 * vt + li) * P64 + (32 * ks + 8 * g) * 2);
            const float dec = *(const LAS float*)(lds + O_DEC + 4 * (16 * ib + li));
            __builtin_amdgcn_sched_barrier(0);
#pragma unroll
            for (int vt = 0; vt < 4; ++vt) {
                const int v0 = 64 * vh + 16 * vt;
                f32x4 o = {0.f, 0.f, 0.f, 0.f};
#pragma unroll
                for (int s = 0; s < 2; ++s) o = __builtin_amdgcn_mfma_f32_16x16x32_bf16(TR_JOIN(vl[vt][s], vhh[vt][s]), pfr[s], o, 0, 0, 0);
#pragma unroll
                for (int ks = 0; ks < 2; ++ks) o = __builtin_amdgcn_mfma_f32_16x16x32_bf16(sfr[vt][ks], qF[ks], o, 0, 0, 0);
                if (dir == 0) { u32x2 ov; ov.x = (unsigned)f2bf(o.x) | ((unsigned)f2bf(o.y) << 16); ov.y = (unsigned)f2bf(o.z) | ((unsigned)f2bf(o.w) << 16);
                    *(u32x2*)(OFB + mi * 512 + h * 128 + v0 + 4 * g) = ov; }
                else { const u32x2 f = ofr[vt];
                    o.x += bflo(f.x); o.y += bfhi(f.x); o.z += bflo(f.y); o.w += bfhi(f.y); oo[vt] = o; ss += (o.x * o.x + o.y * o.y) + (o.z * o.z + o.w * o.w); }
                f32x4 sn = S[vt] * dec;
#pragma unroll
                for (int s = 0; s < 2; ++s) sn = __builtin_amdgcn_mfma_f32_16x16x32_bf16(TR_JOIN(vl[vt][s], vhh[vt][s]), TR_JOIN(kl[s], kh2[s]), sn, 0, 0, 0);
                S[vt] = sn;
            }
        }
        if (dir) { ss += __shfl_xor(ss, 16); ss += __shfl_xor(ss, 32); if (g == 0) red[vh * 64 + 16 * ib + li] = ss; }
        __syncthreads();
        if (dir) {
            const float rstd = 1.0f / sqrtf((red[16 * ib + li] + red[64 + 16 * ib + li]) * (1.0f / 128.0f) + EPS);
#pragma unroll
            for (int vt = 0; vt < 4; ++vt) { const int v0 = 64 * vh + 16 * vt;
                const u32x2 og = ogr[vt]; const f32x4 gn = *(const LAS f32x4*)(gns + v0 + 4 * g);
                u32x2 ov; ov.x = cvt_pk_bf16(oo[vt].x * rstd * gn.x * pg8::silu_f(bflo(og.x)), oo[vt].y * rstd * gn.y * pg8::silu_f(bfhi(og.x)));
                ov.y = cvt_pk_bf16(oo[vt].z * rstd * gn.z * pg8::silu_f(bflo(og.y)), oo[vt].w * rstd * gn.w * pg8::silu_f(bfhi(og.y)));
                *(u32x2*)(OC + mi * 512 + h * 128 + v0 + 4 * g) = ov; }
            if (cc + 1 < 32) GLA_LOAD_O(cc + 1);
        }
#pragma unroll
        for (int vt = 0; vt < 4; ++vt)
#pragma unroll
            for (int r = 0; r < 4; ++r) *(LAS bf16_t*)(lds + O_S + (64 * vh + 16 * vt + 4 * g + r) * P64 + (16 * ib + li) * 2) = f2bf(S[vt][r]);
    }
    __syncthreads();
  }
#undef GLA_LOAD
#undef GLA_LOAD_O
}
constexpr int NPH = 15;
enum { P_F1A = 0, P_F1B, P_N1, P_M1, P_PREP, P_ATT, P_NA, P_GLA, P_GLC, P_M4, P_M5, P_N2, P_F2A, P_F2B, P_N3 };
constexpr int NGP = 1 + DEPTH * NPH;
struct Args { const float* in[18]; float* out; unsigned char* ws; int gp_lo, gp_hi; };

typedef decltype(__builtin_amdgcn_kernarg_segment_ptr()) kargp_t;
__device__ __forceinline__ unsigned long long karg_q(int byte_off) { kargp_t p_ = __builtin_amdgcn_kernarg_segment_ptr(); asm volatile("" : "+s"(p_));
    return *(const unsigned long long __attribute__((address_space(4)))*)((const char __attribute__((address_space(4)))*)p_ + byte_off); }
__global__ void __launch_bounds__(512, 2) fwd(Args args) {
    extern __shared__ __attribute__((aligned(16))) unsigned char lds_raw[];
    LAS unsigned char* const lds0 = (LAS unsigned char*)lds_raw;
    const int G0 = gridDim.x, wg0 = blockIdx.x;
#define PENV LAS unsigned char* lds = lds0; int G = G0, wg = wg0; asm volatile("" : "+s"(lds), "+s"(G), "+s"(wg)); const int NGW = G * 8; (void)NGW; (void)lds; (void)wg
    volatile LAS unsigned* MISC = (volatile LAS unsigned*)(lds0 + MISC_OFF);
    volatile LAS unsigned long long* PT = (volatile LAS unsigned long long*)(lds0 + PTAB_OFF);
    { const int t0 = threadIdx.x;
      for (int u = t0; u < (LDS_BYTES - LDSCTL_OFF) / 4; u += 512) ((LAS unsigned*)(lds0 + LDSCTL_OFF))[u] = 0u;
      __syncthreads();
      __syncthreads(); }
#if ONE_LAUNCH
    constexpr int lo = 0, hi = NGP;
#else
    const int lo = args.gp_lo, hi = args.gp_hi;
#endif
    XcdBarrier bar; bar.bar = (unsigned*)(args.ws + WS_CTL) + CW_BAR; bar.x = 0; bar.st = nullptr;
    if (hi - lo > 1) bar = xcd_barrier_setup((unsigned*)(args.ws + WS_CTL) + CW_BAR, MISC + 8);
#define SEAM(gp) do { if ((gp) + 1 < hi) xcd_barrier(bar); } while (0)
#define INP(i) ((const float*)(const GAS float*)karg_q(8 * (i)))
#define WSP() ((unsigned char*)(GAS unsigned char*)karg_q(8 * 19))
#define XP() ((float*)(GAS float*)karg_q(8 * 18))
#define TIDS() PENV; const int tid = opaque_tid(), lane = tid & 63, wave = __builtin_amdgcn_readfirstlane(tid >> 6), gw = wg * 8 + wave; (void)tid; (void)lane; (void)wave; (void)gw

    if (((PHASE_MASK >> 31) & 1u) && lo <= 0 && 0 < hi) {
        TIDS(); unsigned char* ws = WSP(); bf16_t* XB = (bf16_t*)(ws + WS_XN); float* RSTD = (float*)(ws + WS_RSTD);
        LayerW w; w.w_in = INP(3); w.w_bra = INP(10); w.w_brb = INP(11); w.w_brc = INP(12); w.w_out = INP(13); w.f1i = INP(14); w.f1o = INP(15); w.f2i = INP(16); w.f2o = INP(17); w.ng = INP(2);
        phase_weights(w, ws, lds, gw, NGW, wave, lane);
        const float* xp = INP(0); const float* xs = INP(1);
        for (int m = gw; m < M; m += NGW) {
            const float* src = m < 16 * SEQ ? xp + (size_t)m * D : xs + (size_t)(m - 16 * SEQ) * D;
            const f32x4* xr = (const f32x4*)src + lane; f32x4 x[8]; float s = 0.f;
#pragma unroll
            for (int j = 0; j < 8; ++j) { x[j] = xr[64 * j]; s += (x[j].x * x[j].x + x[j].y * x[j].y) + (x[j].z * x[j].z + x[j].w * x[j].w); }
            u32x2* o8 = (u32x2*)(XB + (size_t)m * D) + lane;
#pragma unroll
            for (int j = 0; j < 8; ++j) { u32x2 wv; wv.x = cvt_pk_bf16(x[j].x, x[j].y); wv.y = cvt_pk_bf16(x[j].z, x[j].w); o8[64 * j] = wv; }
            const float rstd = 1.0f / sqrtf(wave_sum(s) * (1.0f / D) + EPS);
            if (lane == 0) RSTD[m] = rstd;
        }
        SEAM(0);
    }
    for (int l = 0; l < DEPTH; ++l) {
        const int gp0 = 1 + l * NPH;
        if (gp0 + NPH <= lo || gp0 >= hi) continue;
#define IN(p) (((PHASE_MASK >> (p)) & 1u) && lo <= gp0 + (p) && gp0 + (p) < hi)
#define FFN_PAIR(ff, pa, pb) do { \
        if (IN(pa)) { PENV; unsigned char* ws = WSP(); pg8::Gemm g{(const bf16_t*)(ws + WS_XN), (const bf16_t*)(ws + ((ff) ? WS_WF2I : WS_WF1I)), M, 2 * FF, D, D}; pg8::StaticOrder S; S.init(M, 2 * FF, G, wg, WGM_FI); \
            pg8::EpiSwiGLU E{(bf16_t*)(ws + WS_H), (const float*)(ws + WS_RSTD)}; pg8::gemm_phase<pg8::EpiSwiGLU, pg8::StaticOrder, true, true>(lds, g, S, E); if ((DUP_MASK >> (pa)) & 1u) pg8::gemm_phase<pg8::EpiSwiGLU, pg8::StaticOrder, true, true>(lds, g, S, E); SEAM(gp0 + (pa)); } \
        if (IN(pb)) { PENV; unsigned char* ws = WSP(); pg8::Gemm g{(const bf16_t*)(ws + WS_H), (const bf16_t*)(ws + ((ff) ? WS_WF2O : WS_WF1O)), M, D, FF, FF}; pg8::StaticOrder S; S.init(M, D, G, wg, WGM_FO); \
            pg8::EpiBf16Plain E{(bf16_t*)(ws + WS_Y), D}; pg8::gemm_phase<pg8::EpiBf16Plain, pg8::StaticOrder, true, true>(lds, g, S, E); if ((DUP_MASK >> (pb)) & 1u) pg8::gemm_phase<pg8::EpiBf16Plain, pg8::StaticOrder, true, true>(lds, g, S, E); SEAM(gp0 + (pb)); } } while (0)
#define NORM_PHASE(p, ipost, coef, last) do { if (IN(p)) { TIDS(); unsigned char* ws = WSP(); const float* ng = INP(2) + (size_t)l * 6 * D; \
            phase_norm((bf16_t*)(ws + WS_XN), (const bf16_t*)(ws + WS_Y), (float*)(ws + WS_RSTD), (last) ? XP() : nullptr, ng + (ipost) * D, (coef), gw, NGW, lane);

        FFN_PAIR(0, P_F1A, P_F1B);
        NORM_PHASE(P_N1, 1, 0.5f, false) SEAM(gp0 + P_N1); } } while (0);
        if (IN(P_M1)) { PENV;
            unsigned char* ws = WSP();
            pg8::Gemm g{(const bf16_t*)(ws + WS_XN), (const bf16_t*)(ws + WS_WIN), M, NIN_PAD, D, D}; pg8::StaticOrder S; S.init(M, NIN_PAD, G, wg, WGM_M1);
            pg8::EpiProj E{(bf16_t*)(ws + WS_PROJ), (bf16_t*)(ws + WS_GATES), (float*)(ws + WS_LR), INP(4) + (size_t)l * 3 * D, (const float*)(ws + WS_RSTD)};
            pg8::gemm_phase<pg8::EpiProj, pg8::StaticOrder, true, true>(lds, g, S, E);
            if ((DUP_MASK >> P_M1) & 1u) pg8::gemm_phase<pg8::EpiProj, pg8::StaticOrder, true, true>(lds, g, S, E);
            SEAM(gp0 + P_M1);
        }
        if (IN(P_PREP)) {
            { TIDS(); unsigned char* ws = WSP(); phase_prep((bf16_t*)(ws + WS_PROJ), INP(5) + (size_t)l * 256, lds, gw, NGW, tid, lane); }
            SEAM(gp0 + P_PREP);
        }
        if (IN(P_ATT)) { PENV;
            unsigned char* ws = WSP(); bf16_t* PROJ = (bf16_t*)(ws + WS_PROJ);
            const int ngrp = (G % 8 == 0) ? 8 : 1, xg = wg % ngrp, slot = wg / ngrp, per = G / ngrp;
            for (int gu = slot; gu < 96 / ngrp; gu += per) { const int U = xg * (96 / ngrp) + gu;
                gla_seq_unit(PROJ, (const float*)(ws + WS_LR), INP(7) + (size_t)l * 2 * 16 * 256, INP(8) + (size_t)l * 512, (bf16_t*)(ws + WS_OFB), (bf16_t*)(ws + WS_OC), INP(9) + (size_t)l * 128, lds, U >> 2, U & 3); }
            na_load_bias(INP(6) + (size_t)l * 4 * 15 * 31, lds);
            unsigned* head = (unsigned*)(ws + WS_CTL) + CW_Q + (l * 8 + xg) * 64;
            const int n_att = 1536 / ngrp, n_na = 3072 / ngrp;
            LAS unsigned* qslot = (LAS unsigned*)(lds + MISC_OFF + 64);
            for (;;) {
                __syncthreads();
                if (threadIdx.x == 0) *qslot = __hip_atomic_fetch_add(head, 1u, __ATOMIC_RELAXED, __HIP_MEMORY_SCOPE_AGENT);
                __syncthreads();
                const int idx = __builtin_amdgcn_readfirstlane((int)*(volatile LAS unsigned*)qslot);
                if (idx >= n_att * (1 + ATT_DUP) + n_na) break;
                if (idx < n_att * (1 + ATT_DUP)) { const int idx0 = idx; const int idx = idx0 % n_att;
                    const int rnd = idx >> 5, mem = idx & 31, grp = (ngrp == 8) ? rnd * 8 + xg : rnd;
                    const int b = grp >> 1, kvh = grp & 1, h = kvh * 4 + (mem >> 3), qb = mem & 7;
                    const size_t rowq = (size_t)b * SEQ + qb * 256, rowk = (size_t)b * SEQ;
                    bf16_t* Qp = PROJ + rowq * NPROJ + C_AQ + h * 128;
                    att::attn_dense_body(Qp, PROJ + rowk * NPROJ + C_AK + kvh * 128, PROJ + rowk * NPROJ + C_AV + kvh * 128, (bf16_t*)(ws + WS_OA) + rowq * 1024 + h * 128, SEQ, (char*)lds_raw + 49152);
                } else {
                    na_unit(PROJ, lds, xg * n_na + (idx - n_att * (1 + ATT_DUP)));
                }
            }
            SEAM(gp0 + P_GLA);
        }
        if (IN(P_M4)) { PENV;
            { unsigned char* ws = WSP(); pg8::Gemm g{(const bf16_t*)(ws + WS_OA), (const bf16_t*)(ws + WS_WBRA), M, D, 1024, 1024}; pg8::StaticOrder S; S.init(M, D, G, wg, WGM_M45);
              pg8::EpiMerge<true> E{(const bf16_t*)(ws + WS_GATES), (bf16_t*)(ws + WS_MG)}; pg8::gemm_phase<pg8::EpiMerge<true>, pg8::StaticOrder, true, true>(lds, g, S, E); }
            { unsigned char* ws = WSP(); pg8::Gemm g{(const bf16_t*)(ws + WS_PROJ) + C_BQ, (const bf16_t*)(ws + WS_WBRB), M, D, 512, NPROJ}; pg8::StaticOrder S; S.init(M, D, G, wg, WGM_M45);
              pg8::EpiMerge<false> E{(const bf16_t*)(ws + WS_GATES) + D, (bf16_t*)(ws + WS_MG)}; pg8::gemm_phase<pg8::EpiMerge<false>, pg8::StaticOrder, true, true>(lds, g, S, E); }
            { unsigned char* ws = WSP(); pg8::Gemm g{(const bf16_t*)(ws + WS_OC), (const bf16_t*)(ws + WS_WBRC), M, D, 512, 512}; pg8::StaticOrder S; S.init(M, D, G, wg, WGM_M45);
              pg8::EpiMerge<false> E{(const bf16_t*)(ws + WS_GATES) + 2 * D, (bf16_t*)(ws + WS_MG)}; pg8::gemm_phase<pg8::EpiMerge<false>, pg8::StaticOrder, true, true>(lds, g, S, E); }
            if ((DUP_MASK >> P_M4) & 1u) {
            { unsigned char* ws = WSP(); pg8::Gemm g{(const bf16_t*)(ws + WS_OA), (const bf16_t*)(ws + WS_WBRA), M, D, 1024, 1024}; pg8::StaticOrder S; S.init(M, D, G, wg, WGM_M45);
              pg8::EpiMerge<true> E{(const bf16_t*)(ws + WS_GATES), (bf16_t*)(ws + WS_MG)}; pg8::gemm_phase<pg8::EpiMerge<true>, pg8::StaticOrder, true, true>(lds, g, S, E); }
            { unsigned char* ws = WSP(); pg8::Gemm g{(const bf16_t*)(ws + WS_PROJ) + C_BQ, (const bf16_t*)(ws + WS_WBRB), M, D, 512, NPROJ}; pg8::StaticOrder S; S.init(M, D, G, wg, WGM_M45);
              pg8::EpiMerge<false> E{(const bf16_t*)(ws + WS_GATES) + D, (bf16_t*)(ws + WS_MG)}; pg8::gemm_phase<pg8::EpiMerge<false>, pg8::StaticOrder, true, true>(lds, g, S, E); }
            { unsigned char* ws = WSP(); pg8::Gemm g{(const bf16_t*)(ws + WS_OC), (const bf16_t*)(ws + WS_WBRC), M, D, 512, 512}; pg8::StaticOrder S; S.init(M, D, G, wg, WGM_M45);
              pg8::EpiMerge<false> E{(const bf16_t*)(ws + WS_GATES) + 2 * D, (bf16_t*)(ws + WS_MG)}; pg8::gemm_phase<pg8::EpiMerge<false>, pg8::StaticOrder, true, true>(lds, g, S, E); }
            }
            SEAM(gp0 + P_M4);
        }
        if (IN(P_M5)) { PENV;
            unsigned char* ws = WSP();
            pg8::Gemm g{(const bf16_t*)(ws + WS_MG), (const bf16_t*)(ws + WS_WOUT), M, D, D, D}; pg8::StaticOrder S; S.init(M, D, G, wg, WGM_M45);
            pg8::EpiBf16Plain E{(bf16_t*)(ws + WS_Y), D};
            pg8::gemm_phase<pg8::EpiBf16Plain, pg8::StaticOrder, true, true>(lds, g, S, E);
            if ((DUP_MASK >> P_M5) & 1u) pg8::gemm_phase<pg8::EpiBf16Plain, pg8::StaticOrder, true, true>(lds, g, S, E);
            SEAM(gp0 + P_M5);
        }
        NORM_PHASE(P_N2, 3, 1.0f, false) SEAM(gp0 + P_N2); } } while (0);
        FFN_PAIR(1, P_F2A, P_F2B);
        NORM_PHASE(P_N3, 5, 0.5f, (l + 1 == DEPTH))
            if (l + 1 < DEPTH) { LayerW w; w.w_in = INP(3) + (size_t)(l + 1) * D * NIN; w.w_bra = INP(10) + (size_t)(l + 1) * 1024 * D; w.w_brb = INP(11) + (size_t)(l + 1) * 512 * D; w.w_brc = INP(12) + (size_t)(l + 1) * 512 * D;
                w.w_out = INP(13) + (size_t)(l + 1) * D * D; w.f1i = INP(14) + (size_t)(l + 1) * D * 2 * FF; w.f1o = INP(15) + (size_t)(l + 1) * FF * D; w.f2i = INP(16) + (size_t)(l + 1) * D * 2 * FF; w.f2o = INP(17) + (size_t)(l + 1) * FF * D; w.ng = INP(2) + (size_t)(l + 1) * 6 * D;
                phase_weights(w, ws, lds, gw, NGW, wave, lane); if ((DUP_MASK >> 20) & 1u) phase_weights(w, ws, lds, gw, NGW, wave, lane); }
            SEAM(gp0 + P_N3); } } while (0);
#undef FFN_PAIR
#undef NORM_PHASE
#undef IN
    }
#undef SEAM
}

extern "C" void kernel_launch(void* const* d_in, const int* in_sizes, int n_in, void* d_out, int out_size, void* d_ws, size_t ws_size, hipStream_t stream) {
    static int grid = 0;
    if (grid == 0) {
        if (n_in != 18 || out_size != M * D || ws_size < WS_END) { fprintf(stderr, "kernel_launch: unexpected shapes: n_in %d out %d ws %zu (need %zu)\n", n_in, out_size, ws_size, (size_t)WS_END); grid = -1; return; }
        int dev = 0, cus = 0, per_cu = 0;
        if (hipGetDevice(&dev) != hipSuccess || hipDeviceGetAttribute(&cus, hipDeviceAttributeMultiprocessorCount, dev) != hipSuccess) { grid = -1; return; }
        if (hipFuncSetAttribute((const void*)fwd, hipFuncAttributeMaxDynamicSharedMemorySize, LDS_BYTES) != hipSuccess) { fprintf(stderr, "kernel_launch: hipFuncSetAttribute failed\n"); grid = -1; return; }
        if (hipOccupancyMaxActiveBlocksPerMultiprocessor(&per_cu, (const void*)fwd, 512, LDS_BYTES) != hipSuccess || per_cu < 1) fprintf(stderr, "kernel_launch: occupancy query says %d\n", per_cu);
        (void)hipGetLastError();
        grid = cus;
    }
    if (grid < 0) return;
    (void)hipMemsetAsync((char*)d_ws + WS_CTL, 0, CTL_BYTES, stream);
    Args a{};
    for (int i = 0; i < 18; ++i) a.in[i] = (const float*)d_in[i];
    a.out = (float*)d_out; a.ws = (unsigned char*)d_ws;
#if ONE_LAUNCH
    a.gp_lo = 0; a.gp_hi = NGP;
    hipLaunchKernelGGL(fwd, dim3(grid), dim3(512), LDS_BYTES, stream, a);
#else
    for (int gp = 0; gp < NGP; ++gp) { a.gp_lo = gp; a.gp_hi = gp + 1; hipLaunchKernelGGL(fwd, dim3(grid), dim3(512), LDS_BYTES, stream, a); }
#endif
    const hipError_t le = hipPeekAtLastError();
    if (le != hipSuccess) fprintf(stderr, "kernel_launch: launch failed: %s\n", hipGetErrorName(le));
}
```

Baseline: 36.41 ms.

## Fuse three gated branch projections into one K-concatenated GEMM with mid-K rescaling

The three branch outputs (GQA, neighbourhood attention, GLA) are now written side by side into one wide buffer, and their weights are transposed into one concatenated matrix. The three separate branch GEMMs, each doing a read-modify-write merge, become one GEMM with K=2048. Per-branch gates are applied by rescaling the accumulator at the K boundaries by the ratio g_prev/g_next, and the last gate is applied in the epilogue. This removes two passes over the MG output buffer and two GEMM phase startups. In exchange it needs a gate clamp to avoid dividing by zero, adds reciprocal rounding error, and uses a larger workspace.

```diff
diff --git a/kernel.hip b/kernel.hip
--- a/kernel.hip
+++ b/kernel.hip
@@ -67,11 +67,11 @@
 constexpr size_t WS_H = WS_BIG;
 constexpr size_t WS_Y = WS_BIG + 528 * MiB;
 constexpr size_t WS_OFB = WS_BIG + 1014 * MiB;
-constexpr size_t WS_OC = WS_OFB + 48 * MiB;
-constexpr size_t WS_MG = WS_OFB + 96 * MiB;
+constexpr size_t WS_MG = WS_OFB + 48 * MiB;
 constexpr size_t WS_RSTD = WS_MG + 192 * MiB;
 constexpr size_t WS_OA = WS_RSTD + 1 * MiB;
-constexpr size_t WS_END = WS_OA + 96 * MiB;
+constexpr int LDOM = 2048, OM_B = 1024, OM_C = 1536;
+constexpr size_t WS_END = WS_OA + 192 * MiB;
 constexpr int CW_Q = 32768;
 static_assert(WS_Y + (size_t)M * D * 4 <= WS_LR, "Y inside GATES region");
 constexpr int CW_BAR = 4096;
@@ -121,7 +121,7 @@
 };
 
 struct EpiF32 {
-    static constexpr bool PERM = false, AFTER_DRAIN = false;
+    static constexpr bool PERM = false, AFTER_DRAIN = false, HAS_MID = false;
     float* C; int ldc;
     __device__ __forceinline__ void operator()(const f32x4 (&acc)[2][2][4][2], const Unit& u, int wr, int wc, int fr, int fq) const {
         const int row0 = u.pm * BM + wr * 64 + fr, col0 = u.pn * BM + wc * 32 + 4 * fq;
@@ -136,7 +136,7 @@
     }
 };
 struct EpiBf16Plain {
-    static constexpr bool PERM = true, AFTER_DRAIN = false;
+    static constexpr bool PERM = true, AFTER_DRAIN = false, HAS_MID = false;
     bf16_t* C; int ldc;
     __device__ __forceinline__ void operator()(const f32x4 (&acc)[2][2][4][2], const Unit& u, int wr, int wc, int fr, int fq) const {
         const int row0 = u.pm * BM + wr * 64 + fr, col0 = u.pn * BM + wc * 32 + 8 * fq;
@@ -153,7 +153,7 @@
 __device__ __forceinline__ float silu_f(float g) { return g * __builtin_amdgcn_rcpf(1.0f + __builtin_amdgcn_exp2f(-1.4426950408889634f * g)); }
 __device__ __forceinline__ float sigmoid_f(float g) { return __builtin_amdgcn_rcpf(1.0f + __builtin_amdgcn_exp2f(-1.4426950408889634f * g)); }
 struct EpiSwiGLU {
-    static constexpr bool PERM = true, AFTER_DRAIN = false;
+    static constexpr bool PERM = true, AFTER_DRAIN = false, HAS_MID = false;
     bf16_t* H; const float* rstd;
     __device__ __forceinline__ void operator()(const f32x4 (&acc)[2][2][4][2], const Unit& u, int wr, int wc, int fr, int fq) const {
         const int row0 = u.pm * BM + wr * 64 + fr, col0 = u.pn * HALF + wc * 32 + 8 * fq;
@@ -167,8 +167,9 @@
                 *(u32x4*)p = w; }
     }
 };
+__device__ __forceinline__ float gate_f(float x) { return fmaxf(sigmoid_f(x), 1e-30f); }
 struct EpiProj {
-    static constexpr bool PERM = true, AFTER_DRAIN = false;
+    static constexpr bool PERM = true, AFTER_DRAIN = false, HAS_MID = false;
     bf16_t* PROJ; bf16_t* GATES; float* LR; const float* gbias; const float* rstd;
     __device__ __forceinline__ void operator()(const f32x4 (&acc)[2][2][4][2], const Unit& u, int wr, int wc, int fr, int fq) const {
         const int row0 = u.pm * BM + wr * 64 + fr;
@@ -192,8 +193,8 @@
 #pragma unroll
                     for (int m = 0; m < 4; ++m) { bf16_t* p = GATES + (size_t)(row0 + ai * HALF + m * 16) * NGATE + col0 + bj * HALF; const float rs = rstd[row0 + ai * HALF + m * 16];
                         const f32x4 v0 = acc[ai][bj][m][0] * rs + b0, v1 = acc[ai][bj][m][1] * rs + b1;
-                        u32x4 w; w.x = cvt_pk_bf16(sigmoid_f(v0[0]), sigmoid_f(v0[1])); w.y = cvt_pk_bf16(sigmoid_f(v0[2]), sigmoid_f(v0[3]));
-                        w.z = cvt_pk_bf16(sigmoid_f(v1[0]), sigmoid_f(v1[1])); w.w = cvt_pk_bf16(sigmoid_f(v1[2]), sigmoid_f(v1[3]));
+                        u32x4 w; w.x = cvt_pk_bf16(gate_f(v0[0]), gate_f(v0[1])); w.y = cvt_pk_bf16(gate_f(v0[2]), gate_f(v0[3]));
+                        w.z = cvt_pk_bf16(gate_f(v1[0]), gate_f(v1[1])); w.w = cvt_pk_bf16(gate_f(v1[2]), gate_f(v1[3]));
                         *(u32x4*)p = w; }
                 asm volatile("" ::: "memory"); }
         } else {
@@ -207,25 +208,49 @@
         }
     }
 };
-template <bool FIRST> struct EpiMerge {
-    static constexpr bool PERM = true, AFTER_DRAIN = false;
+struct EpiMerge3 {
+    static constexpr bool PERM = true, AFTER_DRAIN = false, HAS_MID = true;
+    static constexpr int MID0 = 1024 / BK, MID1 = 1536 / BK;
     const bf16_t* G; bf16_t* MG;
+    __device__ __forceinline__ void mid(f32x4 (&acc)[2][2][4][2], const Unit& u, int seg, int wr, int wc, int fr, int fq) const {
+        const int row0 = u.pm * BM + wr * 64 + fr, col0 = u.pn * BM + wc * 32 + 8 * fq;
+        const bf16_t* Gn = G + (size_t)row0 * NGATE + seg * D + col0;
+#pragma unroll
+        for (int ai = 0; ai < 2; ++ai) {
+            u32x4 gn[4][2], gd[4][2];
+#pragma unroll
+            for (int m = 0; m < 4; ++m)
+#pragma unroll
+                for (int bj = 0; bj < 2; ++bj) { const bf16_t* p = Gn + (size_t)(ai * HALF + m * 16) * NGATE + bj * HALF; gn[m][bj] = *(const u32x4*)p; gd[m][bj] = *(const u32x4*)(p + D); }
+#pragma unroll
+            for (int m = 0; m < 4; ++m)
+#pragma unroll
+                for (int bj = 0; bj < 2; ++bj) { const u32x4 n = gn[m][bj], d = gd[m][bj];
+                    const f32x4 r0 = { bflo(n.x) * __builtin_amdgcn_rcpf(bflo(d.x)), bfhi(n.x) * __builtin_amdgcn_rcpf(bfhi(d.x)), bflo(n.y) * __builtin_amdgcn_rcpf(bflo(d.y)), bfhi(n.y) * __builtin_amdgcn_rcpf(bfhi(d.y)) };
+                    const f32x4 r1 = { bflo(n.z) * __builtin_amdgcn_rcpf(bflo(d.z)), bfhi(n.z) * __builtin_amdgcn_rcpf(bfhi(d.z)), bflo(n.w) * __builtin_amdgcn_rcpf(bflo(d.w)), bfhi(n.w) * __builtin_amdgcn_rcpf(bfhi(d.w)) };
+                    acc[ai][bj][m][0] = acc[ai][bj][m][0] * r0; acc[ai][bj][m][1] = acc[ai][bj][m][1] * r1; }
+            asm volatile("" ::: "memory");
+        }
+    }
     __device__ __forceinline__ void operator()(const f32x4 (&acc)[2][2][4][2], const Unit& u, int wr, int wc, int fr, int fq) const {
         const int row0 = u.pm * BM + wr * 64 + fr, col0 = u.pn * BM + wc * 32 + 8 * fq;
-#pragma unroll
-        for (int ai = 0; ai < 2; ++ai)
-#pragma unroll
-            for (int m = 0; m < 4; ++m) { const size_t r = (size_t)(row0 + ai * HALF + m * 16);
-#pragma unroll
-                for (int bj = 0; bj < 2; ++bj) { const u32x4 g = *(const u32x4*)(G + r * NGATE + col0 + bj * HALF);
-                    const f32x4 v0 = acc[ai][bj][m][0], v1 = acc[ai][bj][m][1];
-                    float o[8] = { bflo(g.x) * v0[0], bfhi(g.x) * v0[1], bflo(g.y) * v0[2], bfhi(g.y) * v0[3], bflo(g.z) * v1[0], bfhi(g.z) * v1[1], bflo(g.w) * v1[2], bfhi(g.w) * v1[3] };
-                    bf16_t* p = MG + r * D + col0 + bj * HALF;
-                    if (!FIRST) { const u32x4 old = *(const u32x4*)p;
-                        o[0] += bflo(old.x); o[1] += bfhi(old.x); o[2] += bflo(old.y); o[3] += bfhi(old.y); o[4] += bflo(old.z); o[5] += bfhi(old.z); o[6] += bflo(old.w); o[7] += bfhi(old.w); }
-                    u32x4 w; w.x = cvt_pk_bf16(o[0], o[1]); w.y = cvt_pk_bf16(o[2], o[3]); w.z = cvt_pk_bf16(o[4], o[5]); w.w = cvt_pk_bf16(o[6], o[7]);
-                    *(u32x4*)p = w; }
-                asm volatile("" ::: "memory"); }
+        const bf16_t* Gc = G + (size_t)row0 * NGATE + 2 * D + col0;
+#pragma unroll
+        for (int ai = 0; ai < 2; ++ai) {
+            u32x4 gc[4][2];
+#pragma unroll
+            for (int m = 0; m < 4; ++m)
+#pragma unroll
+                for (int bj = 0; bj < 2; ++bj) gc[m][bj] = *(const u32x4*)(Gc + (size_t)(ai * HALF + m * 16) * NGATE + bj * HALF);
+#pragma unroll
+            for (int m = 0; m < 4; ++m)
+#pragma unroll
+                for (int bj = 0; bj < 2; ++bj) { const u32x4 g = gc[m][bj]; const f32x4 v0 = acc[ai][bj][m][0], v1 = acc[ai][bj][m][1];
+                    u32x4 w; w.x = cvt_pk_bf16(bflo(g.x) * v0[0], bfhi(g.x) * v0[1]); w.y = cvt_pk_bf16(bflo(g.y) * v0[2], bfhi(g.y) * v0[3]);
+                    w.z = cvt_pk_bf16(bflo(g.z) * v1[0], bfhi(g.z) * v1[1]); w.w = cvt_pk_bf16(bflo(g.w) * v1[2], bfhi(g.w) * v1[3]);
+                    *(u32x4*)(MG + (size_t)(row0 + ai * HALF + m * 16) * D + col0 + bj * HALF) = w; }
+            asm volatile("" ::: "memory");
+        }
     }
 };
 
@@ -287,6 +312,7 @@
         const unsigned nA = has_next ? (unsigned)nxt.pm * tstepA : cA, nB = has_next ? (unsigned)nxt.pn * tstepB : cB;
         for (int t = 0; t < nt; t += 2) {
             const bool last = (t == nt - 2);
+            if constexpr (Epi::HAS_MID) { if (t == Epi::MID0 || t == Epi::MID1) E.mid(acc, cur, t == Epi::MID0 ? 0 : 1, wr, wc, fr, fq); }
             const unsigned a1 = cA + (unsigned)(t + 1) * kstep;
             const unsigned a2 = last ? nA : cA + (unsigned)(t + 2) * kstep, b2 = last ? nB : cB + (unsigned)(t + 2) * kstep;
             const unsigned a3 = a2 + kstep, b3 = b2 + kstep;
@@ -353,7 +379,7 @@
 constexpr int DH = 128, NW = 8, QBLK = 32, KVBLK = 64;
 constexpr float SCALE = 0.088388347648318440f;
 constexpr float THR = 8.f;
-constexpr int LD = NPROJ, LDO = 1024;
+constexpr int LD = NPROJ, LDO = 2048;
 constexpr size_t SHM_V = KVBLK * DH * 2, SHM_K = KVBLK * DH * 2, SHM_ATTN = 2 * SHM_V + 2 * SHM_K + NW * 64 * 4;
 #define KSWZ(row, colB) ((row) * 256 + ((colB) ^ (((row) & 7) << 4)))
 #define SBAR() __builtin_amdgcn_sched_barrier(0)
@@ -558,7 +584,8 @@
     __syncthreads();
 }
 
-__device__ __forceinline__ void transpose_item(const float* W, int ldw, int K, int k0, int srccol0, bf16_t* WT, int dstrow0, LAS float* scr, int lane, const float* kgain = nullptr) {
+__device__ __forceinline__ void transpose_item(const float* W, int ldw, int K, int k0, int srccol0, bf16_t* WT, int dstrow0, LAS float* scr, int lane, const float* kgain = nullptr, int ldt = 0) {
+    const int KT = ldt ? ldt : K;
     constexpr int P = 36;
     const int n4 = (lane & 7) * 4, kr = lane >> 3;
     f32x4 v[8];
@@ -580,7 +607,7 @@
 #pragma unroll
     for (int j = 0; j < 4; ++j) { const int n = (lane >> 3) + 8 * j; const LAS float* s = scr + (8 * c) * P + n;
         u32x4 o; o.x = cvt_pk_bf16(s[0 * P], s[1 * P]); o.y = cvt_pk_bf16(s[2 * P], s[3 * P]); o.z = cvt_pk_bf16(s[4 * P], s[5 * P]); o.w = cvt_pk_bf16(s[6 * P], s[7 * P]);
-        *(u32x4*)(WT + (size_t)(dstrow0 + n) * K + k0 + 8 * c) = o; }
+        *(u32x4*)(WT + (size_t)(dstrow0 + n) * KT + k0 + 8 * c) = o; }
     LDS_WAIT(); asm volatile("" ::: "memory");
 }
 struct LayerW { const float *w_in, *w_bra, *w_brb, *w_brc, *w_out, *f1i, *f1o, *f2i, *f2o, *ng; };
@@ -604,9 +631,9 @@
         if (r < 2 * I_FO) { const int which = r / I_FO; r -= which * I_FO; const int nb = r % (D / 32), kb = r / (D / 32);
             transpose_item(which ? w.f2o : w.f1o, D, FF, kb * 64, nb * 32, (bf16_t*)(ws + (which ? WS_WF2O : WS_WF1O)), nb * 32, scr, lane); continue; } r -= 2 * I_FO;
         if (r < I_BA) { const int nb = r % (D / 32), kb = r / (D / 32);
-            transpose_item(w.w_bra, D, 1024, kb * 64, nb * 32, (bf16_t*)(ws + WS_WBRA), nb * 32, scr, lane); continue; } r -= I_BA;
+            transpose_item(w.w_bra, D, 1024, kb * 64, nb * 32, (bf16_t*)(ws + WS_WBRA), nb * 32, scr, lane, nullptr, LDOM); continue; } r -= I_BA;
         if (r < 2 * I_BB) { const int which = r / I_BB; r -= which * I_BB; const int nb = r % (D / 32), kb = r / (D / 32);
-            transpose_item(which ? w.w_brc : w.w_brb, D, 512, kb * 64, nb * 32, (bf16_t*)(ws + (which ? WS_WBRC : WS_WBRB)), nb * 32, scr, lane); continue; } r -= 2 * I_BB;
+            transpose_item(which ? w.w_brc : w.w_brb, D, 512, kb * 64, nb * 32, (bf16_t*)(ws + WS_WBRA) + (which ? OM_C : OM_B), nb * 32, scr, lane, nullptr, LDOM); continue; } r -= 2 * I_BB;
         { const int nb = r % (D / 32), kb = r / (D / 32);
             transpose_item(w.w_out, D, D, kb * 64, nb * 32, (bf16_t*)(ws + WS_WOUT), nb * 32, scr, lane); }
     }
@@ -664,7 +691,7 @@
 }
 #define TR_JOIN(L, H) ((bf16x8){L[0], L[1], L[2], L[3], H[0], H[1], H[2], H[3]})
 __device__ __forceinline__ bf16x8 pack8(const float* x) { u32x4 w; w.x = cvt_pk_bf16(x[0], x[1]); w.y = cvt_pk_bf16(x[2], x[3]); w.z = cvt_pk_bf16(x[4], x[5]); w.w = cvt_pk_bf16(x[6], x[7]); return *reinterpret_cast<bf16x8*>(&w); }
-__device__ __forceinline__ void na_unit(bf16_t* PROJ, LAS unsigned char* lds, int u) {
+__device__ __forceinline__ void na_unit(const bf16_t* PROJ, bf16_t* OB  , LAS unsigned char* lds, int u) {
     const int tid = opaque_tid(), lane = tid & 63, w = __builtin_amdgcn_readfirstlane(tid >> 6);
     constexpr int PV = 272, O_V = 0, O_RPB = 2 * 64 * PV;
     LAS float* rpbs = (LAS float*)(lds + O_RPB);
@@ -760,7 +787,7 @@
         const float inv = 1.0f / l_run;
 #pragma unroll
         for (int vt = 0; vt < 4; ++vt) { u32x2 ov; ov.x = cvt_pk_bf16(o[vt].x * inv, o[vt].y * inv); ov.y = cvt_pk_bf16(o[vt].z * inv, o[vt].w * inv);
-            *(u32x2*)(PROJ + tq * NPROJ + C_BQ + h * 128 + 64 * vh + 16 * vt + 4 * g) = ov; }
+            *(u32x2*)(OB + tq * LDOM + h * 128 + 64 * vh + 16 * vt + 4 * g) = ov; }
         __syncthreads();
     }
 }
@@ -922,7 +949,7 @@
                 const u32x2 og = ogr[vt]; const f32x4 gn = *(const LAS f32x4*)(gns + v0 + 4 * g);
                 u32x2 ov; ov.x = cvt_pk_bf16(oo[vt].x * rstd * gn.x * pg8::silu_f(bflo(og.x)), oo[vt].y * rstd * gn.y * pg8::silu_f(bfhi(og.x)));
                 ov.y = cvt_pk_bf16(oo[vt].z * rstd * gn.z * pg8::silu_f(bflo(og.y)), oo[vt].w * rstd * gn.w * pg8::silu_f(bfhi(og.y)));
-                *(u32x2*)(OC + mi * 512 + h * 128 + v0 + 4 * g) = ov; }
+                *(u32x2*)(OC + mi * LDOM + h * 128 + v0 + 4 * g) = ov; }
             if (cc + 1 < 32) GLA_LOAD_O(cc + 1);
         }
 #pragma unroll
@@ -1015,7 +1042,7 @@
             unsigned char* ws = WSP(); bf16_t* PROJ = (bf16_t*)(ws + WS_PROJ);
             const int ngrp = (G % 8 == 0) ? 8 : 1, xg = wg % ngrp, slot = wg / ngrp, per = G / ngrp;
             for (int gu = slot; gu < 96 / ngrp; gu += per) { const int U = xg * (96 / ngrp) + gu;
-                gla_seq_unit(PROJ, (const float*)(ws + WS_LR), INP(7) + (size_t)l * 2 * 16 * 256, INP(8) + (size_t)l * 512, (bf16_t*)(ws + WS_OFB), (bf16_t*)(ws + WS_OC), INP(9) + (size_t)l * 128, lds, U >> 2, U & 3); }
+                gla_seq_unit(PROJ, (const float*)(ws + WS_LR), INP(7) + (size_t)l * 2 * 16 * 256, INP(8) + (size_t)l * 512, (bf16_t*)(ws + WS_OFB), (bf16_t*)(ws + WS_OA) + OM_C, INP(9) + (size_t)l * 128, lds, U >> 2, U & 3); }
             na_load_bias(INP(6) + (size_t)l * 4 * 15 * 31, lds);
             unsigned* head = (unsigned*)(ws + WS_CTL) + CW_Q + (l * 8 + xg) * 64;
             const int n_att = 1536 / ngrp, n_na = 3072 / ngrp;
@@ -1031,28 +1058,19 @@
                     const int b = grp >> 1, kvh = grp & 1, h = kvh * 4 + (mem >> 3), qb = mem & 7;
                     const size_t rowq = (size_t)b * SEQ + qb * 256, rowk = (size_t)b * SEQ;
                     bf16_t* Qp = PROJ + rowq * NPROJ + C_AQ + h * 128;
-                    att::attn_dense_body(Qp, PROJ + rowk * NPROJ + C_AK + kvh * 128, PROJ + rowk * NPROJ + C_AV + kvh * 128, (bf16_t*)(ws + WS_OA) + rowq * 1024 + h * 128, SEQ, (char*)lds_raw + 49152);
+                    att::attn_dense_body(Qp, PROJ + rowk * NPROJ + C_AK + kvh * 128, PROJ + rowk * NPROJ + C_AV + kvh * 128, (bf16_t*)(ws + WS_OA) + rowq * LDOM + h * 128, SEQ, (char*)lds_raw + 49152);
                 } else {
-                    na_unit(PROJ, lds, xg * n_na + (idx - n_att * (1 + ATT_DUP)));
+                    na_unit(PROJ, (bf16_t*)(ws + WS_OA) + OM_B, lds, xg * n_na + (idx - n_att * (1 + ATT_DUP)));
                 }
             }
             SEAM(gp0 + P_GLA);
         }
         if (IN(P_M4)) { PENV;
-            { unsigned char* ws = WSP(); pg8::Gemm g{(const bf16_t*)(ws + WS_OA), (const bf16_t*)(ws + WS_WBRA), M, D, 1024, 1024}; pg8::StaticOrder S; S.init(M, D, G, wg, WGM_M45);
-              pg8::EpiMerge<true> E{(const bf16_t*)(ws + WS_GATES), (bf16_t*)(ws + WS_MG)}; pg8::gemm_phase<pg8::EpiMerge<true>, pg8::StaticOrder, true, true>(lds, g, S, E); }
-            { unsigned char* ws = WSP(); pg8::Gemm g{(const bf16_t*)(ws + WS_PROJ) + C_BQ, (const bf16_t*)(ws + WS_WBRB), M, D, 512, NPROJ}; pg8::StaticOrder S; S.init(M, D, G, wg, WGM_M45);
-              pg8::EpiMerge<false> E{(const bf16_t*)(ws + WS_GATES) + D, (bf16_t*)(ws + WS_MG)}; pg8::gemm_phase<pg8::EpiMerge<false>, pg8::StaticOrder, true, true>(lds, g, S, E); }
-            { unsigned char* ws = WSP(); pg8::Gemm g{(const bf16_t*)(ws + WS_OC), (const bf16_t*)(ws + WS_WBRC), M, D, 512, 512}; pg8::StaticOrder S; S.init(M, D, G, wg, WGM_M45);
-              pg8::EpiMerge<false> E{(const bf16_t*)(ws + WS_GATES) + 2 * D, (bf16_t*)(ws + WS_MG)}; pg8::gemm_phase<pg8::EpiMerge<false>, pg8::StaticOrder, true, true>(lds, g, S, E); }
-            if ((DUP_MASK >> P_M4) & 1u) {
-            { unsigned char* ws = WSP(); pg8::Gemm g{(const bf16_t*)(ws + WS_OA), (const bf16_t*)(ws + WS_WBRA), M, D, 1024, 1024}; pg8::StaticOrder S; S.init(M, D, G, wg, WGM_M45);
-              pg8::EpiMerge<true> E{(const bf16_t*)(ws + WS_GATES), (bf16_t*)(ws + WS_MG)}; pg8::gemm_phase<pg8::EpiMerge<true>, pg8::StaticOrder, true, true>(lds, g, S, E); }
-            { unsigned char* ws = WSP(); pg8::Gemm g{(const bf16_t*)(ws + WS_PROJ) + C_BQ, (const bf16_t*)(ws + WS_WBRB), M, D, 512, NPROJ}; pg8::StaticOrder S; S.init(M, D, G, wg, WGM_M45);
-              pg8::EpiMerge<false> E{(const bf16_t*)(ws + WS_GATES) + D, (bf16_t*)(ws + WS_MG)}; pg8::gemm_phase<pg8::EpiMerge<false>, pg8::StaticOrder, true, true>(lds, g, S, E); }
-            { unsigned char* ws = WSP(); pg8::Gemm g{(const bf16_t*)(ws + WS_OC), (const bf16_t*)(ws + WS_WBRC), M, D, 512, 512}; pg8::StaticOrder S; S.init(M, D, G, wg, WGM_M45);
-              pg8::EpiMerge<false> E{(const bf16_t*)(ws + WS_GATES) + 2 * D, (bf16_t*)(ws + WS_MG)}; pg8::gemm_phase<pg8::EpiMerge<false>, pg8::StaticOrder, true, true>(lds, g, S, E); }
-            }
+            unsigned char* ws = WSP();
+            pg8::Gemm g{(const bf16_t*)(ws + WS_OA), (const bf16_t*)(ws + WS_WBRA), M, D, LDOM, LDOM}; pg8::StaticOrder S; S.init(M, D, G, wg, WGM_M45);
+            pg8::EpiMerge3 E{(const bf16_t*)(ws + WS_GATES), (bf16_t*)(ws + WS_MG)};
+            pg8::gemm_phase<pg8::EpiMerge3, pg8::StaticOrder, true, true>(lds, g, S, E);
+            if ((DUP_MASK >> P_M4) & 1u) pg8::gemm_phase<pg8::EpiMerge3, pg8::StaticOrder, true, true>(lds, g, S, E);
             SEAM(gp0 + P_M4);
         }
         if (IN(P_M5)) { PENV;
```

New measurement: 35.62 ms. -2.2%, faster.
